# Kernel optimization log

Measured on AMD Instinct MI355X. Metric: run time of the kernel, lower is better.

Reference implementation:

```python
"""Hybrid streaming encoder trunk: one inference step over two groups of requests sharing the same weights.

Each of DEPTH layers applies:
  x += 0.5 * SwiGLU_1(RMSNorm(x))                         (macaron half-step FFN)
  u  = RMSNorm(x) @ w_in                                  (one combined projection, D_MODEL -> D_MIX)
  u[..., :512]  -> S5 head group (32 groups x 16 ch, 64-dim complex diagonal state each, ZOH, associative scan, GELU + GLU)
  u[..., 512:]  -> multi-scale pooling group (4 groups x 128 ch, trailing means over 2/4/8/16 frames minus self,
                   per-group linear map, per-channel scale)
  x += concat(RMSNorm(s5_out), RMSNorm(pool_out)) @ w_out (one output projection)
  x += 0.5 * SwiGLU_2(RMSNorm(x))
and a final RMSNorm.

Inputs:
  x_prompt       (BATCH, SEQ, D_MODEL)        first frames of new streams (positions 0..SEQ-1, no history)
  x_sample       (DEC_BATCH, DEC_SEQ, D_MODEL) next frames of running streams (positions PAST_LEN..)
  state_s5_re    (DEPTH, DEC_BATCH, S5_GROUPS, S5_STATE)  real part of carried S5 state
  state_s5_im    (DEPTH, DEC_BATCH, S5_GROUPS, S5_STATE)  imaginary part of carried S5 state
  state_pool     (DEPTH, DEC_BATCH, POOL_HIST, POOL_WIDTH) last POOL_HIST pooling-group inputs
  weights (stacked over DEPTH).

Returns the tuple
  (y_prompt      (BATCH, SEQ, D_MODEL),
   y_sample      (DEC_BATCH, DEC_SEQ, D_MODEL),
   new_s5_re_prompt (DEPTH, BATCH, S5_GROUPS, S5_STATE),
   new_s5_im_prompt (DEPTH, BATCH, S5_GROUPS, S5_STATE),
   new_pool_prompt  (DEPTH, BATCH, POOL_HIST, POOL_WIDTH),
   new_s5_re_sample (DEPTH, DEC_BATCH, S5_GROUPS, S5_STATE),
   new_s5_im_sample (DEPTH, DEC_BATCH, S5_GROUPS, S5_STATE),
   new_pool_sample  (DEPTH, DEC_BATCH, POOL_HIST, POOL_WIDTH))
"""
import math
import jax, jax.numpy as jnp
from jax import lax

D_MODEL = 1024
BATCH = 2
SEQ = 8192
DEPTH = 2
DEC_BATCH = 16
DEC_SEQ = 64

D_MIX = D_MODEL
S5_WIDTH = D_MIX // 2
S5_CH = 16
S5_GROUPS = S5_WIDTH // S5_CH
S5_STATE = 64
POOL_WIDTH = D_MIX - S5_WIDTH
POOL_WINDOWS = (2, 4, 8, 16)
POOL_GROUPS = len(POOL_WINDOWS)
POOL_CH = POOL_WIDTH // POOL_GROUPS
POOL_HIST = max(POOL_WINDOWS) - 1
D_FF = 2816
EPS = 1e-6
DT_MIN = 1e-3
DT_MAX = 1e-1


def rms_norm(x, g):
    xf = x.astype(jnp.float32)
    y = xf * lax.rsqrt(jnp.mean(xf * xf, axis=-1, keepdims=True) + EPS)
    return (y * g.astype(jnp.float32)).astype(x.dtype)


def swiglu(x, w_gate, w_up, w_down):
    return (jax.nn.silu(x @ w_gate) * (x @ w_up)) @ w_down


def complex_combine(e1, e2):
    a1r, a1i, b1r, b1i = e1
    a2r, a2i, b2r, b2i = e2
    ar = a1r * a2r - a1i * a2i
    ai = a1r * a2i + a1i * a2r
    br = a2r * b1r - a2i * b1i + b2r
    bi = a2r * b1i + a2i * b1r + b2i
    return (ar, ai, br, bi)


def s5_mixer(u, lam_re, lam_im, log_dt, b_re, b_im, c_re, c_im, d, w_glu, b_glu, h0_re, h0_im):
    bsz, length, _ = u.shape
    uf = u.astype(jnp.float32).reshape(bsz, length, S5_GROUPS, S5_CH)
    dt = jnp.exp(log_dt.astype(jnp.float32))[:, None]
    lr = lam_re.astype(jnp.float32)
    li = lam_im.astype(jnp.float32)
    mag = jnp.exp(lr * dt)
    ar = mag * jnp.cos(li * dt)
    ai = mag * jnp.sin(li * dt)
    den = lr * lr + li * li
    nr = ar - 1.0
    ni = ai
    kr = (nr * lr + ni * li) / den
    ki = (ni * lr - nr * li) / den
    br = b_re.astype(jnp.float32)
    bi = b_im.astype(jnp.float32)
    bbar_r = kr[..., None] * br - ki[..., None] * bi
    bbar_i = kr[..., None] * bi + ki[..., None] * br
    xr = jnp.einsum('blgh,gph->blgp', uf, bbar_r)
    xi = jnp.einsum('blgh,gph->blgp', uf, bbar_i)
    if h0_re is not None:
        h0r = h0_re.astype(jnp.float32)
        h0i = h0_im.astype(jnp.float32)
        xr = xr.at[:, 0].add(ar * h0r - ai * h0i)
        xi = xi.at[:, 0].add(ar * h0i + ai * h0r)
    a_r = jnp.broadcast_to(ar, (1, length, S5_GROUPS, S5_STATE))
    a_i = jnp.broadcast_to(ai, (1, length, S5_GROUPS, S5_STATE))
    _, _, hr, hi = lax.associative_scan(complex_combine, (a_r, a_i, xr, xi), axis=1)
    y = (jnp.einsum('blgp,ghp->blgh', hr, c_re.astype(jnp.float32))
         - jnp.einsum('blgp,ghp->blgh', hi, c_im.astype(jnp.float32))
         + d.astype(jnp.float32) * uf)
    g = jax.nn.gelu(y.reshape(bsz, length, S5_WIDTH))
    out = g * jax.nn.sigmoid(g @ w_glu.astype(jnp.float32) + b_glu.astype(jnp.float32))
    return out.astype(u.dtype), hr[:, -1], hi[:, -1]


def pool_mixer(v, w_pool, scale, hist):
    bsz, length, _ = v.shape
    vf = v.astype(jnp.float32)
    if hist is None:
        ext = jnp.pad(vf, ((0, 0), (POOL_HIST, 0), (0, 0)))
    else:
        ext = jnp.concatenate([hist.astype(jnp.float32), vf], axis=1)
    cs = jnp.cumsum(jnp.pad(ext, ((0, 0), (1, 0), (0, 0))), axis=1)
    t = jnp.arange(length, dtype=jnp.float32)[None, :, None]
    outs = []
    for gi, w in enumerate(POOL_WINDOWS):
        sl = slice(gi * POOL_CH, (gi + 1) * POOL_CH)
        win = (cs[:, POOL_HIST + 1:POOL_HIST + 1 + length, sl]
               - cs[:, POOL_HIST + 1 - w:POOL_HIST + 1 - w + length, sl])
        cnt = jnp.minimum(t + 1.0, float(w)) if hist is None else float(w)
        outs.append((win / cnt - vf[..., sl]) @ w_pool[gi].astype(jnp.float32))
    out = jnp.concatenate(outs, axis=-1) * scale.astype(jnp.float32)
    tail = ext[:, -POOL_HIST:]
    return out.astype(v.dtype), tail.astype(v.dtype)


def layer(x, lp, h0_re, h0_im, hist):
    x = x + 0.5 * swiglu(rms_norm(x, lp['n1']), lp['f1g'], lp['f1u'], lp['f1d'])
    u = rms_norm(x, lp['nm']) @ lp['w_in']
    s5_out, hr, hi = s5_mixer(u[..., :S5_WIDTH], lp['lre'], lp['lim'], lp['ldt'], lp['bre'], lp['bim'],
                              lp['cre'], lp['cim'], lp['d'], lp['wglu'], lp['bglu'], h0_re, h0_im)
    pool_out, tail = pool_mixer(u[..., S5_WIDTH:], lp['wpool'], lp['pscale'], hist)
    m = jnp.concatenate([rms_norm(s5_out, lp['gs5']), rms_norm(pool_out, lp['gpool'])], axis=-1)
    x = x + m @ lp['w_out']
    x = x + 0.5 * swiglu(rms_norm(x, lp['n2']), lp['f2g'], lp['f2u'], lp['f2d'])
    return x, hr.astype(x.dtype), hi.astype(x.dtype), tail


def setup_inputs(seed: int = 0) -> dict:
    key = jax.random.key(seed)
    ks = iter(jax.random.split(key, 40))
    f32 = jnp.float32

    def nrm(shape, scale):
        return jax.random.normal(next(ks), shape, f32) * scale

    def gain(shape):
        return 1.0 + nrm(shape, 0.02)

    n = jnp.arange(S5_STATE, dtype=f32)
    lam_re = -0.5 + nrm((DEPTH, S5_GROUPS, S5_STATE), 0.01)
    lam_im = math.pi * n[None, None, :] + nrm((DEPTH, S5_GROUPS, S5_STATE), 0.01)
    log_dt = jax.random.uniform(next(ks), (DEPTH, S5_GROUPS), f32, math.log(DT_MIN), math.log(DT_MAX))

    return {
        'x_prompt': nrm((BATCH, SEQ, D_MODEL), 1.0),
        'x_sample': nrm((DEC_BATCH, DEC_SEQ, D_MODEL), 1.0),
        'state_s5_re': nrm((DEPTH, DEC_BATCH, S5_GROUPS, S5_STATE), 0.3),
        'state_s5_im': nrm((DEPTH, DEC_BATCH, S5_GROUPS, S5_STATE), 0.3),
        'state_pool': nrm((DEPTH, DEC_BATCH, POOL_HIST, POOL_WIDTH), 1.0),
        'norm_ffn1': gain((DEPTH, D_MODEL)),
        'ffn1_w_gate': nrm((DEPTH, D_MODEL, D_FF), D_MODEL ** -0.5),
        'ffn1_w_up': nrm((DEPTH, D_MODEL, D_FF), D_MODEL ** -0.5),
        'ffn1_w_down': nrm((DEPTH, D_FF, D_MODEL), D_FF ** -0.5),
        'norm_mix': gain((DEPTH, D_MODEL)),
        'w_in': nrm((DEPTH, D_MODEL, D_MIX), D_MODEL ** -0.5),
        's5_lambda_re': lam_re,
        's5_lambda_im': lam_im,
        's5_log_dt': log_dt,
        's5_b_re': nrm((DEPTH, S5_GROUPS, S5_STATE, S5_CH), (2 * S5_CH) ** -0.5),
        's5_b_im': nrm((DEPTH, S5_GROUPS, S5_STATE, S5_CH), (2 * S5_CH) ** -0.5),
        's5_c_re': nrm((DEPTH, S5_GROUPS, S5_CH, S5_STATE), (2 * S5_STATE) ** -0.5 * 4.0),
        's5_c_im': nrm((DEPTH, S5_GROUPS, S5_CH, S5_STATE), (2 * S5_STATE) ** -0.5 * 4.0),
        's5_d': nrm((DEPTH, S5_GROUPS, S5_CH), 1.0),
        's5_w_glu': nrm((DEPTH, S5_WIDTH, S5_WIDTH), S5_WIDTH ** -0.5),
        's5_b_glu': nrm((DEPTH, S5_WIDTH), 0.02),
        'pool_w': nrm((DEPTH, POOL_GROUPS, POOL_CH, POOL_CH), POOL_CH ** -0.5),
        'pool_scale': gain((DEPTH, POOL_WIDTH)),
        'gn_s5': gain((DEPTH, S5_WIDTH)),
        'gn_pool': gain((DEPTH, POOL_WIDTH)),
        'w_out': nrm((DEPTH, D_MIX, D_MODEL), D_MIX ** -0.5),
        'norm_ffn2': gain((DEPTH, D_MODEL)),
        'ffn2_w_gate': nrm((DEPTH, D_MODEL, D_FF), D_MODEL ** -0.5),
        'ffn2_w_up': nrm((DEPTH, D_MODEL, D_FF), D_MODEL ** -0.5),
        'ffn2_w_down': nrm((DEPTH, D_FF, D_MODEL), D_FF ** -0.5),
        'norm_final': gain((D_MODEL,)),
    }


def reference(x_prompt, x_sample, state_s5_re, state_s5_im, state_pool,
              norm_ffn1, ffn1_w_gate, ffn1_w_up, ffn1_w_down,
              norm_mix, w_in, s5_lambda_re, s5_lambda_im, s5_log_dt,
              s5_b_re, s5_b_im, s5_c_re, s5_c_im, s5_d, s5_w_glu, s5_b_glu,
              pool_w, pool_scale, gn_s5, gn_pool, w_out,
              norm_ffn2, ffn2_w_gate, ffn2_w_up, ffn2_w_down, norm_final):
    xp = x_prompt
    xs = x_sample
    p_re, p_im, p_pool = [], [], []
    s_re, s_im, s_pool = [], [], []
    for l in range(DEPTH):
        lp = {
            'n1': norm_ffn1[l], 'f1g': ffn1_w_gate[l], 'f1u': ffn1_w_up[l], 'f1d': ffn1_w_down[l],
            'nm': norm_mix[l], 'w_in': w_in[l],
            'lre': s5_lambda_re[l], 'lim': s5_lambda_im[l], 'ldt': s5_log_dt[l],
            'bre': s5_b_re[l], 'bim': s5_b_im[l], 'cre': s5_c_re[l], 'cim': s5_c_im[l],
            'd': s5_d[l], 'wglu': s5_w_glu[l], 'bglu': s5_b_glu[l],
            'wpool': pool_w[l], 'pscale': pool_scale[l],
            'gs5': gn_s5[l], 'gpool': gn_pool[l], 'w_out': w_out[l],
            'n2': norm_ffn2[l], 'f2g': ffn2_w_gate[l], 'f2u': ffn2_w_up[l], 'f2d': ffn2_w_down[l],
        }
        xp, hr, hi, tail = layer(xp, lp, None, None, None)
        p_re.append(hr)
        p_im.append(hi)
        p_pool.append(tail)
        xs, hr, hi, tail = layer(xs, lp, state_s5_re[l], state_s5_im[l], state_pool[l])
        s_re.append(hr)
        s_im.append(hi)
        s_pool.append(tail)
    y_prompt = rms_norm(xp, norm_final)
    y_sample = rms_norm(xs, norm_final)
    return (y_prompt, y_sample,
            jnp.stack(p_re), jnp.stack(p_im), jnp.stack(p_pool),
            jnp.stack(s_re), jnp.stack(s_im), jnp.stack(s_pool))
```

## Files before the change

### kernel.hip

```cpp
#include <hip/hip_runtime.h>
#include <cstdio>
#include <cstdint>
#include <cmath>
#define DEFER_L1 600
#define XL_SEAMS 1
#define I8U 1
namespace pg8 {
__device__ __forceinline__ int fresh_lane() { int l; asm volatile("v_mbcnt_lo_u32_b32 %0, -1, 0\n\tv_mbcnt_hi_u32_b32 %0, -1, %0" : "=v"(l)); return l; }
__device__ __forceinline__ float shfl_xor_l(float v, int mask, int lane) { return __builtin_bit_cast(float, __builtin_amdgcn_ds_bpermute((lane ^ mask) << 2, __builtin_bit_cast(int, v))); }
#define PG8_LAS __attribute__((address_space(3)))
typedef unsigned short bf16_t;
typedef short bf16x8 __attribute__((ext_vector_type(8)));
typedef float f32x4 __attribute__((ext_vector_type(4)));
typedef int i32x4 __attribute__((ext_vector_type(4)));
typedef unsigned u32x4 __attribute__((ext_vector_type(4)));
typedef unsigned u32x2 __attribute__((ext_vector_type(2)));
constexpr int BM = 256, BK = 64, HALF = 128, HTB = HALF * BK * 2  , STAGE_BYTES = 8 * HTB, NXCD = 8, WGM = 4;

__host__ __device__ __forceinline__ int lds_byte(int r, int c) { const int st = (r >> 4) * 2 + (c >> 5), rr = r & 15, cc = c & 31, ob = rr * 64 + cc * 2; return st * 1024 + (ob ^ (((ob >> 9) & 1) << 5)); }
__host__ __device__ __forceinline__ void stage_rc(int b, int& R, int& C) { const int st = b / 1024, sb = b % 1024, swz = sb ^ (((sb >> 9) & 1) << 5); R = (st >> 1) * 16 + swz / 64; C = (st & 1) * 32 + (swz % 64) / 2; }
__host__ __device__ __forceinline__ int perm32(int rho) { const int n = rho >> 4, i = rho & 15; return 8 * (i >> 2) + 4 * n + (i & 3); }

struct Unit { int pm, pn, nt; };
struct Gemm { const bf16_t* A; const bf16_t* Bt; int K, lda, ldb, a_pn_off, xrow0; };

struct StaticOrder {
    int nM, nN, nwg, G, c, ntf;
    __host__ __device__ __forceinline__ void init(int M, int N, int K, int G_, int c_) { nM = M / BM; nN = N / BM; nwg = nM * nN; G = G_; c = c_; ntf = K / BK; }
    __host__ __device__ __forceinline__ Unit next(int i) const {
        Unit u; u.pm = 0; u.pn = 0; u.nt = 0;
        const long L = (long)i * G + c; if (c < 0 || L >= nwg) return u;
        int wgid = (int)L; { const int q = nwg / NXCD, r = nwg % NXCD, xcd = wgid % NXCD, off = wgid / NXCD; wgid = (xcd < r ? xcd * (q + 1) : r * (q + 1) + (xcd - r) * q) + off; }
        const int nig = WGM * nN, gid = wgid / nig, fm = gid * WGM, gsz = (nM - fm) < WGM ? (nM - fm) : WGM;
        u.pm = fm + ((wgid % nig) % gsz); u.pn = (wgid % nig) / gsz; u.nt = ntf; return u;
    }
};

constexpr int RS_ROWS = 272, RS_STRIDE = RS_ROWS + 256;
template <int NP> __device__ __forceinline__ void rs_table(PG8_LAS float* rt, int row0, int xrow0, int tid);
template <bool RIDER, class Epi, class Sched>
__device__ __forceinline__ void gemm_phase(PG8_LAS unsigned char* lds, const int tid, const int wid, const Gemm g, const Sched& S, const Epi& E) {
    const int lane = tid & 63, wr = wid >> 2, wc = wid & 3, fr = lane & 15, fq = lane >> 4;
    unsigned voffA[2], voffB[2];
#pragma unroll
    for (int i = 0; i < 2; ++i) { int R, C; stage_rc(tid * 16 + i * 8192, R, C); const int Rb = Epi::PERM ? ((R & ~31) + perm32(R & 31)) : R;
        voffA[i] = (unsigned)(R * g.lda + C) * 2u; voffB[i] = (unsigned)(Rb * g.ldb + C) * 2u; }
    const size_t kstep = (size_t)(BK * 2);
    const size_t hstepA = (size_t)HALF * g.lda * 2, hstepB = (size_t)HALF * g.ldb * 2;
    const size_t tstepA = 2 * hstepA, tstepB = 2 * hstepB;
    const size_t pnoffA = (size_t)g.a_pn_off * 2;
    const unsigned ldsw = (unsigned)wid * 1024u;
    const int aoff = lds_byte(wr * 64 + fr, fq * 8), boff = lds_byte(wc * 32 + fr, fq * 8);
    unsigned voffX = 0; const int xoff = lds_byte(fr, fq * 8);
    if (RIDER) { int R, C; stage_rc((wid * 16 + (lane & 15)) * 16, R, C); voffX = (unsigned)(R * g.lda + C) * 2u; }
    static_assert(!RIDER || Epi::PERM, "rider phases use the permuted column order");
    PG8_LAS float* rtab = (PG8_LAS float*)(lds + STAGE_BYTES + 4096 + 1024);
#define PG8_SA(b, h) (((b) * 2 + (h)) * HTB)
#define PG8_SB(b, h) ((4 + (b) * 2 + (h)) * HTB)
#define PG8_STAGE_(bufoff, gbase, voff, aux) do { _Pragma("unroll") for (int _i = 0; _i < 2; ++_i) \
        __builtin_amdgcn_global_load_lds((const unsigned*)((const char*)(gbase) + (voff)[_i]), (PG8_LAS unsigned*)(lds + (bufoff) + ldsw + _i * 8192), 16, 0, aux); } while (0)
#define PG8_STAGE(bufoff, gbase, voff) PG8_STAGE_(bufoff, gbase, voff, 0)
#define PG8_STAGEA(bufoff, gbase, voff) PG8_STAGE_(bufoff, gbase, voff, Epi::A_AUX)
#define PG8_LDA(dst, b, h) do { _Pragma("unroll") for (int m = 0; m < 4; ++m) _Pragma("unroll") for (int k = 0; k < 2; ++k) dst[m][k] = *(const PG8_LAS bf16x8*)(lds + PG8_SA(b, h) + aoff + m * 2048 + k * 1024); } while (0)
#define PG8_LDB(dst, b, h) do { _Pragma("unroll") for (int n = 0; n < 2; ++n) _Pragma("unroll") for (int k = 0; k < 2; ++k) dst[n][k] = *(const PG8_LAS bf16x8*)(lds + PG8_SB(b, h) + boff + n * 2048 + k * 1024); } while (0)
#define PG8_MMA(ai, bj, At, Bt) do { __builtin_amdgcn_s_setprio(1); _Pragma("unroll") for (int m = 0; m < 4; ++m) _Pragma("unroll") for (int n = 0; n < 2; ++n) _Pragma("unroll") for (int k = 0; k < 2; ++k) \
        { if constexpr (Epi::I8) acc[ai][bj][m][n] = __builtin_bit_cast(f32x4, __builtin_amdgcn_mfma_i32_16x16x64_i8(__builtin_bit_cast(i32x4, Bt[n][k]), __builtin_bit_cast(i32x4, At[m][k]), __builtin_bit_cast(i32x4, acc[ai][bj][m][n]), 0, 0, 0)); \
          else acc[ai][bj][m][n] = __builtin_amdgcn_mfma_f32_16x16x32_bf16(Bt[n][k], At[m][k], acc[ai][bj][m][n], 0, 0, 0); } __builtin_amdgcn_s_setprio(0); } while (0)
#define PG8_STAGEX(b, gbase) do { if (RIDER) { if (lane < 16) __builtin_amdgcn_global_load_lds((const unsigned*)((const char*)(gbase) + voffX), (PG8_LAS unsigned*)(lds + STAGE_BYTES + (b) * 2048 + wid * 256), 16, 0, 0); } } while (0)
#define PG8_LDX(b) do { if (RIDER) { _Pragma("unroll") for (int k = 0; k < 2; ++k) Ax[k] = *(const PG8_LAS bf16x8*)(lds + STAGE_BYTES + (b) * 2048 + xoff + k * 1024); } } while (0)
#define PG8_MMAX() do { if (RIDER) { __builtin_amdgcn_s_setprio(1); if (wr == 0) { _Pragma("unroll") for (int n = 0; n < 2; ++n) _Pragma("unroll") for (int k = 0; k < 2; ++k) accx[n] = __builtin_amdgcn_mfma_f32_16x16x32_bf16(B0[n][k], Ax[k], accx[n], 0, 0, 0); } \
        else { _Pragma("unroll") for (int n = 0; n < 2; ++n) _Pragma("unroll") for (int k = 0; k < 2; ++k) accx[n] = __builtin_amdgcn_mfma_f32_16x16x32_bf16(B1[n][k], Ax[k], accx[n], 0, 0, 0); } __builtin_amdgcn_s_setprio(0); } } while (0)
#define PG8_WV(n, nr) do { if (RIDER) PG8_WAIT_V(nr); else PG8_WAIT_V(n); } while (0)
#define PG8_WAIT_V(n) asm volatile("s_waitcnt vmcnt(" #n ")" ::: "memory")
#define PG8_WAIT_L(n) asm volatile("s_waitcnt lgkmcnt(" #n ")" ::: "memory")
#define PG8_BAR __builtin_amdgcn_s_barrier()
#define PG8_SCHED __builtin_amdgcn_sched_barrier(0)
    Unit cur = S.next(0), nxt; int ui = 0;
    if (cur.nt == 0) return;
    f32x4 acc[2][2][4][2];
#pragma unroll
    for (int a = 0; a < 2; ++a)
#pragma unroll
        for (int b = 0; b < 2; ++b)
#pragma unroll
            for (int m = 0; m < 4; ++m)
#pragma unroll
                for (int n = 0; n < 2; ++n) acc[a][b][m][n] = (f32x4){0.f, 0.f, 0.f, 0.f};
    bf16x8 At[4][2], B0[2][2], B1[2][2], Ax[2]; f32x4 accx[2] = {{0.f, 0.f, 0.f, 0.f}, {0.f, 0.f, 0.f, 0.f}};
    const size_t xstep = (size_t)16 * g.lda * 2;
    const char* cA = (const char*)g.A + (size_t)cur.pm * tstepA + (size_t)cur.pn * pnoffA; const char* cB = (const char*)g.Bt + (size_t)cur.pn * tstepB;
    const char* cX = (const char*)g.A + (size_t)g.xrow0 * g.lda * 2 + (size_t)cur.pm * xstep + (size_t)cur.pn * pnoffA;
    PG8_STAGE(PG8_SB(0, 0), cB, voffB); PG8_STAGE(PG8_SB(0, 1), cB + hstepB, voffB); PG8_STAGEA(PG8_SA(0, 0), cA, voffA); PG8_STAGEX(0, cX); PG8_STAGEA(PG8_SA(0, 1), cA + hstepA, voffA);
    if constexpr (Epi::RS_NP != 0) {
        for (int i = 0; i < 8; ++i) { const Unit uu = S.next(i); if (uu.nt == 0) break; E.table(rtab + i * RS_STRIDE, uu.pm * BM, RIDER ? g.xrow0 + 16 * uu.pm : -1, tid, uu.pn); }
    }
    if (wr == 1) PG8_BAR;
    PG8_WAIT_V(2); PG8_BAR;
    PG8_STAGE(PG8_SB(1, 0), cB + kstep, voffB); PG8_STAGEA(PG8_SA(1, 0), cA + kstep, voffA); PG8_STAGE(PG8_SB(1, 1), cB + hstepB + kstep, voffB); PG8_STAGEX(1, cX + kstep);
    PG8_WV(6, 7); PG8_BAR;
    for (;;) {
        nxt = S.next(ui + 1); const bool has_next = nxt.nt != 0;
        const char* nA = has_next ? (const char*)g.A + (size_t)nxt.pm * tstepA + (size_t)nxt.pn * pnoffA : cA; const char* nB = has_next ? (const char*)g.Bt + (size_t)nxt.pn * tstepB : cB;
        const char* nX = has_next ? (const char*)g.A + (size_t)g.xrow0 * g.lda * 2 + (size_t)nxt.pm * xstep + (size_t)nxt.pn * pnoffA : cX;
        const int nt = cur.nt;
        for (int t = 0; t < nt; t += 2) {
            const bool last = (t == nt - 2);
            const char* a1 = cA + (size_t)(t + 1) * kstep;
            const char* a2 = last ? nA : cA + (size_t)(t + 2) * kstep; const char* b2 = last ? nB : cB + (size_t)(t + 2) * kstep;
            const char* a3 = a2 + kstep; const char* b3 = b2 + kstep;
            const char* x2 = last ? nX : cX + (size_t)(t + 2) * kstep; const char* x3 = x2 + kstep;
            if constexpr (Epi::MID != 0) { if (t == Epi::MID) { const int ln_ = fresh_lane(); E.mid(acc, accx, cur, wr, ln_ & 15, ln_ >> 4, ln_); } }
            PG8_LDB(B0, 0, 0); PG8_LDB(B1, 0, 1); PG8_SCHED; PG8_LDA(At, 0, 0); PG8_LDX(0); PG8_STAGEA(PG8_SA(1, 1), a1 + hstepA, voffA);
            PG8_WV(8, 9); PG8_WAIT_L(0); PG8_BAR; PG8_MMA(0, 0, At, B0); PG8_MMA(0, 1, At, B1); PG8_MMAX(); PG8_BAR; PG8_SCHED;
            PG8_LDA(At, 0, 1); PG8_STAGE(PG8_SB(0, 0), b2, voffB); PG8_STAGE(PG8_SB(0, 1), b2 + hstepB, voffB); PG8_STAGEA(PG8_SA(0, 0), a2, voffA); PG8_STAGEX(0, x2);
            PG8_WV(8, 9); PG8_WAIT_L(0); PG8_BAR; PG8_MMA(1, 0, At, B0); PG8_MMA(1, 1, At, B1); PG8_BAR; PG8_SCHED;
            PG8_LDB(B0, 1, 0); PG8_LDB(B1, 1, 1); PG8_SCHED; PG8_LDA(At, 1, 0); PG8_LDX(1); PG8_STAGEA(PG8_SA(0, 1), a2 + hstepA, voffA);
            PG8_WV(8, 9); PG8_WAIT_L(0); PG8_BAR; PG8_MMA(0, 0, At, B0); PG8_MMA(0, 1, At, B1); PG8_MMAX(); PG8_BAR; PG8_SCHED;
            PG8_LDA(At, 1, 1); PG8_STAGE(PG8_SB(1, 0), b3, voffB); PG8_STAGE(PG8_SB(1, 1), b3 + hstepB, voffB); PG8_STAGEA(PG8_SA(1, 0), a3, voffA); PG8_STAGEX(1, x3);
            PG8_WV(8, 9); PG8_WAIT_L(0); PG8_BAR; PG8_MMA(1, 0, At, B0); PG8_MMA(1, 1, At, B1); PG8_BAR; PG8_SCHED;
        }
        if (wr == 0) PG8_BAR;
        { const int ln_ = fresh_lane(); E(acc, accx, cur, wr, wc, ln_ & 15, ln_ >> 4, ln_, rtab + (ui & 7) * RS_STRIDE); }
        if (!has_next) break;
#pragma unroll
        for (int a = 0; a < 2; ++a)
#pragma unroll
            for (int b = 0; b < 2; ++b)
#pragma unroll
                for (int m = 0; m < 4; ++m)
#pragma unroll
                    for (int n = 0; n < 2; ++n) acc[a][b][m][n] = (f32x4){0.f, 0.f, 0.f, 0.f};
        accx[0] = (f32x4){0.f, 0.f, 0.f, 0.f}; accx[1] = (f32x4){0.f, 0.f, 0.f, 0.f};
        cur = nxt; cA = nA; cB = nB; cX = nX; ++ui;
        if (wr == 1) PG8_BAR;
    }
    PG8_WAIT_V(0);
    PG8_BAR;
#undef PG8_SA
#undef PG8_SB
#undef PG8_STAGE
#undef PG8_STAGE_
#undef PG8_STAGEA
#undef PG8_LDA
#undef PG8_LDB
#undef PG8_MMA
#undef PG8_STAGEX
#undef PG8_LDX
#undef PG8_MMAX
#undef PG8_WV
#undef PG8_WAIT_V
#undef PG8_WAIT_L
#undef PG8_BAR
#undef PG8_SCHED
}
}
constexpr int D = 1024, FF = 2816, DEPTH = 2;
constexpr int PB = 2, PL = 8192, SB = 16, SL = 64;
constexpr int MP = PB * PL, MS = SB * SL, M = MP + MS;
constexpr int G = 32, P = 64, H = 16, SW = 512, PW = 512, HIST = 15;
constexpr int NSC = M / 32;
constexpr float EPS = 1e-6f;

constexpr size_t MiB = 1u << 20;
constexpr size_t WS_CTL = 0, CTL_ZERO_BYTES = 192 * 1024;
constexpr size_t WS_TAB = 1 * MiB;
constexpr size_t TAB_A = 0, TAB_A32 = 32 * 1024, TAB_BB = 64 * 1024, TAB_C = TAB_BB + 256 * 1024;
constexpr size_t WS_W = 2 * MiB, W_LAYER = 38 * MiB;
constexpr size_t W_UP1 = 0, W_DN1 = 11 * MiB, W_UP2 = W_DN1 + 11 * MiB / 2, W_DN2 = W_UP2 + 11 * MiB, W_IN = W_DN2 + 11 * MiB / 2, W_OUT = W_IN + 2 * MiB, W_GLU = W_OUT + 2 * MiB, W_POOL = W_GLU + MiB / 2;
static_assert(W_POOL + MiB / 4 <= W_LAYER, "weight map");
constexpr size_t WS_XB = WS_W + 2 * W_LAYER;
constexpr size_t WS_SSQ = WS_XB + 34 * MiB;
constexpr size_t WS_SSQS = WS_SSQ + (size_t)M * 32 * 4, WS_SSQP = WS_SSQS + (size_t)M * 16 * 4;
constexpr size_t WS_E = WS_SSQ + 5 * MiB;
constexpr size_t E_BYTES = (size_t)NSC * G * P * 4;
constexpr size_t WS_PRE = WS_E + 17 * MiB;
constexpr size_t WS_H = WS_PRE + 17 * MiB;
constexpr size_t WS_U = WS_H, WS_GB = WS_H + 34 * MiB, WS_MC = WS_H + 51 * MiB;
constexpr size_t WS_END = WS_H + (size_t)M * FF * 2;
static_assert(WS_END <= 256 * MiB && WS_MC + 34 * MiB <= WS_END, "workspace map");
#if defined(I8U)
constexpr bool I8U_ON = true;
#else
constexpr bool I8U_ON = false;
#endif
constexpr size_t WS_XQ = WS_PRE, WS_QSA = WS_SSQ + 4 * MiB + MiB / 2, WS_QSB = WS_QSA + 128 * 1024;
static_assert(WS_SSQP + (size_t)M * 16 * 4 <= WS_QSA && WS_QSB + (size_t)M * 4 <= WS_E, "QS map");
constexpr size_t WS_CMAX = 64 * 1024;
constexpr float QCLIP = 6.0f, QCLIP0 = 5.0f;
struct Args { const float* in[31]; float* out; unsigned char* ws; int ph_lo, ph_hi; };
typedef const __attribute__((address_space(4))) Args* KArgsPtr;
__device__ __forceinline__ const Args& kargs() { KArgsPtr kp = (KArgsPtr)__builtin_amdgcn_kernarg_segment_ptr(); asm volatile("" : "+s"(kp)); return *(const Args*)kp; }
#ifndef A_AUX_RES
#define A_AUX_RES 0
#endif
namespace pg8 {
__device__ __forceinline__ unsigned cvt_pk_bf16(float lo, float hi) { unsigned r; asm volatile("v_cvt_pk_bf16_f32 %0, %1, %2" : "=v"(r) : "v"(lo), "v"(hi)); return r; }
__device__ __forceinline__ float bf_lo(unsigned w) { return __uint_as_float(w << 16); }
__device__ __forceinline__ float bf_hi(unsigned w) { return __uint_as_float(w & 0xffff0000u); }
__device__ __forceinline__ float fast_sigmoid(float v) { return __builtin_amdgcn_rcpf(1.0f + __builtin_amdgcn_exp2f(-1.4426950408889634f * v)); }
__device__ __forceinline__ void unpack8(float (&o)[8], const u32x4 w) { o[0] = bf_lo(w.x); o[1] = bf_hi(w.x); o[2] = bf_lo(w.y); o[3] = bf_hi(w.y); o[4] = bf_lo(w.z); o[5] = bf_hi(w.z); o[6] = bf_lo(w.w); o[7] = bf_hi(w.w); }
__device__ __forceinline__ u32x4 pack8(const float (&o)[8]) { u32x4 w; w.x = cvt_pk_bf16(o[0], o[1]); w.y = cvt_pk_bf16(o[2], o[3]); w.z = cvt_pk_bf16(o[4], o[5]); w.w = cvt_pk_bf16(o[6], o[7]); return w; }
__device__ __forceinline__ float ssq8(const u32x4 w) { float q[8]; unpack8(q, w); float s = 0.f;
#pragma unroll
    for (int e = 0; e < 8; ++e) s += q[e] * q[e];
    return s; }

__device__ __forceinline__ unsigned q8_pack4(float a, float b, float c, float d) {
    const float M_ = 12582912.0f;
    const unsigned b0 = __float_as_uint(__builtin_amdgcn_fmed3f(a, -127.f, 127.f) + M_), b1 = __float_as_uint(__builtin_amdgcn_fmed3f(b, -127.f, 127.f) + M_);
    const unsigned b2 = __float_as_uint(__builtin_amdgcn_fmed3f(c, -127.f, 127.f) + M_), b3 = __float_as_uint(__builtin_amdgcn_fmed3f(d, -127.f, 127.f) + M_);
    return __builtin_amdgcn_perm(b1, b0, 0x0c0c0400u) | __builtin_amdgcn_perm(b3, b2, 0x04000c0cu);
}
template <int NP>
__device__ __forceinline__ float row_rstd1(const float* ssq, int row, int fq, float inv_w, int lane) {
    const float* p = ssq + (size_t)row * NP + (NP / 4) * fq; float s;
    if (NP == 32) { const f32x4 a = *(const f32x4*)p, b = *(const f32x4*)(p + 4); s = ((a[0] + a[1]) + (a[2] + a[3])) + ((b[0] + b[1]) + (b[2] + b[3])); }
    else { const f32x4 a = *(const f32x4*)p; s = (a[0] + a[1]) + (a[2] + a[3]); }
    s += shfl_xor_l(s, 16, lane); s += shfl_xor_l(s, 32, lane);
    return __builtin_amdgcn_rsqf(s * inv_w + EPS);
}
template <int NP>
__device__ __forceinline__ void row_rstd(float (&rs)[2][4], const float* ssq, int row0, int fq, float inv_w, int lane) {
    float part[2][4];
#pragma unroll
    for (int ai = 0; ai < 2; ++ai)
#pragma unroll
        for (int m = 0; m < 4; ++m) { const float* p = ssq + (size_t)(row0 + ai * HALF + m * 16) * NP + (NP / 4) * fq;
            if (NP == 32) { const f32x4 a = *(const f32x4*)p, b = *(const f32x4*)(p + 4); part[ai][m] = ((a[0] + a[1]) + (a[2] + a[3])) + ((b[0] + b[1]) + (b[2] + b[3])); }
            else { const f32x4 a = *(const f32x4*)p; part[ai][m] = (a[0] + a[1]) + (a[2] + a[3]); } }
#pragma unroll
    for (int ai = 0; ai < 2; ++ai)
#pragma unroll
        for (int m = 0; m < 4; ++m) { float s = part[ai][m]; s += shfl_xor_l(s, 16, lane); s += shfl_xor_l(s, 32, lane); rs[ai][m] = __builtin_amdgcn_rsqf(s * inv_w + EPS); }
}
template <int NP, int QIN, int QOUT>
__device__ __forceinline__ void rs_table_q(PG8_LAS float* rt, int row0, int xrow0, int tid, bool qout_on) {
    unsigned char* ws = kargs().ws; const float* ssq = (const float*)(ws + WS_SSQ); const int lane = tid & 63, r = tid >> 1, hf = tid & 1;
    const float* qin = (const float*)(ws + (QIN == 1 ? WS_QSA : WS_QSB)); float* qout = (float*)(ws + (QOUT == 1 ? WS_QSA : WS_QSB));
#pragma unroll
    for (int part = 0; part < 2; ++part) {
        if (part == 1 && !(xrow0 >= 0 && tid < 32)) break;
        const int row = (part == 0 ? row0 : xrow0) + r;
        const f32x4* p = (const f32x4*)(ssq + (size_t)row * NP + hf * (NP / 2)); float s = 0.f;
#pragma unroll
        for (int j = 0; j < NP / 8; ++j) { const f32x4 a = p[j]; s += (a[0] + a[1]) + (a[2] + a[3]); }
        s += shfl_xor_l(s, 1, lane);
        if (hf == 0) { const float rv = __builtin_amdgcn_rsqf(s * (1.0f / D) + EPS); float v = rv;
            if (QIN) v = rv * qin[row] * (1.0f / 127.0f);
            if (QOUT != 0 && qout_on) qout[row] = (QCLIP / 127.0f) * __builtin_amdgcn_rcpf(rv);
            rt[(part == 0 ? 0 : BM) + r] = v; }
    }
}
template <int NP> __device__ __forceinline__ void rs_table(PG8_LAS float* rt, int row0, int xrow0, int tid) { rs_table_q<NP, 0, 0>(rt, row0, xrow0, tid, false); }
template <int QX>
__device__ __forceinline__ void qi_table(PG8_LAS float* rt, int row0, int xrow0, int tid) {
    const float* qs = (const float*)(kargs().ws + (QX == 1 ? WS_QSA : WS_QSB));
    if (tid < BM) rt[tid] = __builtin_amdgcn_rcpf(qs[row0 + tid]);
    else if (xrow0 >= 0 && tid < BM + 16) rt[tid] = __builtin_amdgcn_rcpf(qs[xrow0 + tid - BM]);
}
template <int NP>
__device__ __forceinline__ void put_ssq(float* ssq, int row, int pn, int wc, int h, bool rider, float s, int fq, int lane) {
    s += shfl_xor_l(s, 16, lane); s += shfl_xor_l(s, 32, lane);
    if (fq == 0) { float* p = ssq + (size_t)row * NP + pn * 8 + wc; if (rider) p[h * 4] = s; else { p[0] = s; p[4] = 0.f; } }
}

template <int F>
struct EpiUp {
    int l;
    static constexpr bool PERM = true, I8 = I8U_ON; static constexpr int MID = 0, A_AUX = 0, RS_NP = 32;
    __device__ __forceinline__ void table(PG8_LAS float* rt, int row0, int xrow0, int tid, int pn) const {
        if constexpr (I8) { rs_table_q<32, (F == 0 ? 2 : 1), (F == 1 ? 2 : 0)>(rt, row0, xrow0, tid, l + 1 < DEPTH);
            if (tid < 256) rt[RS_ROWS + tid] = __uint_as_float(((const unsigned*)(kargs().ws + WS_CMAX))[(l * 2 + F) * 2 * FF + (tid >> 7) * FF + pn * HALF + (tid & 127)]); }
        else rs_table<32>(rt, row0, xrow0, tid); }
    static __device__ __forceinline__ float af(float v) { if constexpr (I8) return (float)__builtin_bit_cast(int, v); else return v; }
    __device__ __forceinline__ void operator()(const f32x4 (&acc)[2][2][4][2], const f32x4 (&accx)[2], const Unit& u, int wr, int wc, int fr, int fq, int lane, const PG8_LAS float* rt) const {
        unsigned char* ws = kargs().ws; bf16_t* Hout = (bf16_t*)(ws + WS_H);
        const int row0 = u.pm * BM + wr * 64 + fr, col0 = u.pn * HALF + wc * 32 + 8 * fq;
        float rs[2][4];
#pragma unroll
        for (int ai = 0; ai < 2; ++ai)
#pragma unroll
            for (int m = 0; m < 4; ++m) rs[ai][m] = rt[ai * HALF + wr * 64 + m * 16 + fr];
        typedef float f32x2 __attribute__((ext_vector_type(2)));
        f32x2 cg[4], cu[4];
        if constexpr (I8) { const PG8_LAS f32x4* cp = (const PG8_LAS f32x4*)(rt + RS_ROWS + wc * 32 + 8 * fq); const f32x4 a0 = cp[0], a1 = cp[1], b0 = cp[32], b1 = cp[33];
            cg[0] = (f32x2){a0[0], a0[1]}; cg[1] = (f32x2){a0[2], a0[3]}; cg[2] = (f32x2){a1[0], a1[1]}; cg[3] = (f32x2){a1[2], a1[3]};
            cu[0] = (f32x2){b0[0], b0[1]}; cu[1] = (f32x2){b0[2], b0[3]}; cu[2] = (f32x2){b1[0], b1[1]}; cu[3] = (f32x2){b1[2], b1[3]}; }
#pragma unroll
        for (int ai = 0; ai < 2; ++ai)
#pragma unroll
            for (int m = 0; m < 4; ++m) { const float r = rs[ai][m], rn = -1.4426950408889634f * r, r2 = r * r; u32x4 w;
#pragma unroll
                for (int n = 0; n < 2; ++n)
#pragma unroll
                    for (int hh = 0; hh < 2; ++hh) { f32x2 gg = {af(acc[ai][0][m][n][2 * hh]), af(acc[ai][0][m][n][2 * hh + 1])}, uu = {af(acc[ai][1][m][n][2 * hh]), af(acc[ai][1][m][n][2 * hh + 1])};
                        if constexpr (I8) { gg = gg * cg[n * 2 + hh]; uu = uu * cu[n * 2 + hh]; }
                        const f32x2 t = gg * rn; f32x2 ex; ex.x = __builtin_amdgcn_exp2f(t.x); ex.y = __builtin_amdgcn_exp2f(t.y);
                        const f32x2 dn = ex + 1.0f; f32x2 rc; rc.x = __builtin_amdgcn_rcpf(dn.x); rc.y = __builtin_amdgcn_rcpf(dn.y);
                        const f32x2 hv = ((gg * uu) * r2) * rc; const unsigned pk = cvt_pk_bf16(hv.x, hv.y);
                        if (n == 0 && hh == 0) w.x = pk; else if (n == 0) w.y = pk; else if (hh == 0) w.z = pk; else w.w = pk; }
                *(u32x4*)(Hout + (size_t)(row0 + ai * HALF + m * 16) * FF + col0) = w; }
    }
};

template <bool ROWALPHA, int MIDK, int QX>
struct EpiRes {
    static constexpr bool PERM = true, I8 = false; static constexpr int MID = MIDK, A_AUX = A_AUX_RES, RS_NP = QX ? 32 : 0;
    __device__ __forceinline__ void table(PG8_LAS float* rt, int row0, int xrow0, int tid, int) const { if constexpr (QX != 0) qi_table<QX>(rt, row0, xrow0, tid); }
    float alpha;
    __device__ __forceinline__ void mid(f32x4 (&acc)[2][2][4][2], f32x4 (&accx)[2], const Unit& u, int wr, int fr, int fq, int lane) const {
        unsigned char* ws = kargs().ws; const float* ssqA = (const float*)(ws + WS_SSQS); const float* ssqB = (const float*)(ws + WS_SSQP);
        const int row0 = u.pm * BM + wr * 64 + fr;
        float ra[2][4], rb[2][4]; row_rstd<16>(ra, ssqA, row0, fq, 1.0f / SW, lane); row_rstd<16>(rb, ssqB, row0, fq, 1.0f / PW, lane);
#pragma unroll
        for (int ai = 0; ai < 2; ++ai)
#pragma unroll
            for (int m = 0; m < 4; ++m) { const float q = ra[ai][m] / rb[ai][m];
#pragma unroll
                for (int bj = 0; bj < 2; ++bj)
#pragma unroll
                    for (int n = 0; n < 2; ++n) acc[ai][bj][m][n] = acc[ai][bj][m][n] * q; }
        const int xrow = MP + 16 * u.pm + fr; const float qx = row_rstd1<16>(ssqA, xrow, fq, 1.0f / SW, lane) / row_rstd1<16>(ssqB, xrow, fq, 1.0f / PW, lane);
        accx[0] = accx[0] * qx; accx[1] = accx[1] * qx;
    }
    __device__ __forceinline__ void operator()(const f32x4 (&acc)[2][2][4][2], const f32x4 (&accx)[2], const Unit& u, int wr, int wc, int fr, int fq, int lane, const PG8_LAS float* rt) const {
        unsigned char* ws = kargs().ws; bf16_t* XB = (bf16_t*)(ws + WS_XB); float* ssq_out = (float*)(ws + WS_SSQ); const float* ssqB = (const float*)(ws + WS_SSQP);
        const int row0 = u.pm * BM + wr * 64 + fr, col0 = u.pn * BM + wc * 32 + 8 * fq;
        float al[2][4];
        if (ROWALPHA) row_rstd<16>(al, ssqB, row0, fq, 1.0f / PW, lane);
#pragma unroll
        for (int ai = 0; ai < 2; ++ai)
#pragma unroll
            for (int m = 0; m < 4; ++m) { const int row = row0 + ai * HALF + m * 16; const float a = ROWALPHA ? al[ai][m] * alpha : alpha; float s = 0.f;
                bf16_t* br = XB + (size_t)row * D + col0;
#pragma unroll
                for (int bj = 0; bj < 2; ++bj) { float xv[8], o[8]; unpack8(xv, *(const u32x4*)(br + bj * HALF));
#pragma unroll
                    for (int n = 0; n < 2; ++n)
#pragma unroll
                        for (int e = 0; e < 4; ++e) o[n * 4 + e] = xv[n * 4 + e] + acc[ai][bj][m][n][e] * a;
                    *(u32x4*)(br + bj * HALF) = pack8(o);
                    if constexpr (QX != 0) { const float qi = rt[ai * HALF + wr * 64 + m * 16 + fr];
                        *(u32x2*)(ws + WS_XQ + (size_t)row * D + col0 + bj * HALF) = (u32x2){q8_pack4(o[0] * qi, o[1] * qi, o[2] * qi, o[3] * qi), q8_pack4(o[4] * qi, o[5] * qi, o[6] * qi, o[7] * qi)}; }
#pragma unroll
                    for (int e = 0; e < 8; ++e) s += o[e] * o[e]; }
                put_ssq<32>(ssq_out, row, u.pn, wc, 0, false, s, fq, lane);
                }
        {
            const int row = MP + 16 * u.pm + fr; const float a = ROWALPHA ? row_rstd1<16>(ssqB, row, fq, 1.0f / PW, lane) * alpha : alpha;
            bf16_t* br = XB + (size_t)row * D + col0 + wr * HALF; float xv[8], o[8]; unpack8(xv, *(const u32x4*)br);
#pragma unroll
            for (int n = 0; n < 2; ++n)
#pragma unroll
                for (int e = 0; e < 4; ++e) o[n * 4 + e] = xv[n * 4 + e] + accx[n][e] * a;
            *(u32x4*)br = pack8(o); float s = 0.f;
            if constexpr (QX != 0) { const float qi = rt[BM + fr];
                *(u32x2*)(ws + WS_XQ + (size_t)row * D + col0 + wr * HALF) = (u32x2){q8_pack4(o[0] * qi, o[1] * qi, o[2] * qi, o[3] * qi), q8_pack4(o[4] * qi, o[5] * qi, o[6] * qi, o[7] * qi)}; }
#pragma unroll
            for (int e = 0; e < 8; ++e) s += o[e] * o[e];
            put_ssq<32>(ssq_out, row, u.pn, wc, wr, true, s, fq, lane);
        }
    }
};

struct EpiIn {
    static constexpr bool PERM = true, I8 = false; static constexpr int MID = 0, A_AUX = 0, RS_NP = 32;
    __device__ __forceinline__ void table(PG8_LAS float* rt, int row0, int xrow0, int tid, int) const { rs_table_q<32, 0, (I8U_ON ? 1 : 0)>(rt, row0, xrow0, tid, true); }
    __device__ __forceinline__ void operator()(const f32x4 (&acc)[2][2][4][2], const f32x4 (&accx)[2], const Unit& u, int wr, int wc, int fr, int fq, int lane, const PG8_LAS float* rt) const {
        unsigned char* ws = kargs().ws; bf16_t* U = (bf16_t*)(ws + WS_U);
        const int row0 = u.pm * BM + wr * 64 + fr, col0 = u.pn * BM + wc * 32 + 8 * fq;
        float rs[2][4];
#pragma unroll
        for (int ai = 0; ai < 2; ++ai)
#pragma unroll
            for (int m = 0; m < 4; ++m) rs[ai][m] = rt[ai * HALF + wr * 64 + m * 16 + fr];
#pragma unroll
        for (int ai = 0; ai < 2; ++ai)
#pragma unroll
            for (int m = 0; m < 4; ++m) { bf16_t* ur = U + (size_t)(row0 + ai * HALF + m * 16) * D + col0; const float r = rs[ai][m];
#pragma unroll
                for (int bj = 0; bj < 2; ++bj) { float o[8];
#pragma unroll
                    for (int n = 0; n < 2; ++n)
#pragma unroll
                        for (int e = 0; e < 4; ++e) o[n * 4 + e] = acc[ai][bj][m][n][e] * r;
                    *(u32x4*)(ur + bj * HALF) = pack8(o); } }
        { const int row = MP + 16 * u.pm + fr; const float r = rt[BM + fr]; float o[8];
#pragma unroll
          for (int n = 0; n < 2; ++n)
#pragma unroll
              for (int e = 0; e < 4; ++e) o[n * 4 + e] = accx[n][e] * r;
          *(u32x4*)(U + (size_t)row * D + col0 + wr * HALF) = pack8(o); }
    }
};

template <int MODE>
struct EpiMix {
    static constexpr bool PERM = true, I8 = false; static constexpr int MID = 0, A_AUX = 0, RS_NP = 0;
    __device__ __forceinline__ void table(PG8_LAS float*, int, int, int, int) const {}
    int l;
    __device__ __forceinline__ u32x4 one(const f32x4 a0, const f32x4 a1, const f32x4 v0, const f32x4 v1, const bf16_t* gp) const {
        float o[8];
        if (MODE == 0) { float gg[8]; unpack8(gg, *(const u32x4*)gp);
#pragma unroll
            for (int e = 0; e < 4; ++e) { o[e] = gg[e] * fast_sigmoid(a0[e] + v0[e]); o[4 + e] = gg[4 + e] * fast_sigmoid(a1[e] + v1[e]); } }
        else {
#pragma unroll
            for (int e = 0; e < 4; ++e) { o[e] = a0[e] * v0[e]; o[4 + e] = a1[e] * v1[e]; } }
        return pack8(o);
    }
    __device__ __forceinline__ void operator()(const f32x4 (&acc)[2][2][4][2], const f32x4 (&accx)[2], const Unit& u, int wr, int wc, int fr, int fq, int lane, const PG8_LAS float* rt) const {
        const Args& ka = kargs(); unsigned char* ws = ka.ws; bf16_t* MC = (bf16_t*)(ws + WS_MC) + (MODE == 1 ? SW : 0); const bf16_t* Gb = (const bf16_t*)(ws + WS_GB);
        const float* vec = (MODE == 0 ? ka.in[20] : ka.in[22]) + l * 512; float* ssq_out = (float*)(ws + (MODE == 0 ? WS_SSQS : WS_SSQP));
        const int row0 = u.pm * BM + wr * 64 + fr, col0 = u.pn * BM + wc * 32 + 8 * fq;
        f32x4 vv[2][2];
#pragma unroll
        for (int bj = 0; bj < 2; ++bj)
#pragma unroll
            for (int n = 0; n < 2; ++n) vv[bj][n] = *(const f32x4*)(vec + col0 + bj * HALF + 4 * n);
#pragma unroll
        for (int ai = 0; ai < 2; ++ai)
#pragma unroll
            for (int m = 0; m < 4; ++m) { const int row = row0 + ai * HALF + m * 16; float s = 0.f;
#pragma unroll
                for (int bj = 0; bj < 2; ++bj) { const u32x4 w = one(acc[ai][bj][m][0], acc[ai][bj][m][1], vv[bj][0], vv[bj][1], Gb + (size_t)row * SW + col0 + bj * HALF);
                    *(u32x4*)(MC + (size_t)row * D + col0 + bj * HALF) = w; s += ssq8(w); }
                put_ssq<16>(ssq_out, row, u.pn, wc, 0, false, s, fq, lane);
                }
        { const int row = MP + 16 * u.pm + fr; const int c = col0 + wr * HALF;
          const u32x4 w = one(accx[0], accx[1], wr ? vv[1][0] : vv[0][0], wr ? vv[1][1] : vv[0][1], Gb + (size_t)row * SW + c);
          *(u32x4*)(MC + (size_t)row * D + c) = w; put_ssq<16>(ssq_out, row, u.pn, wc, wr, true, ssq8(w), fq, lane); }
    }
};
}
constexpr int RING_BYTES = 131072, RIDER_BYTES = 4096, LDSCTL_OFF = RING_BYTES + RIDER_BYTES, LDS_BYTES = 155648;

typedef unsigned short bf16;
#define LAS __attribute__((address_space(3)))
typedef unsigned v4u __attribute__((ext_vector_type(4)));
typedef unsigned v2u __attribute__((ext_vector_type(2)));
typedef float f32x4 __attribute__((ext_vector_type(4)));
typedef float f32x2 __attribute__((ext_vector_type(2)));
#define LDS_WAIT() asm volatile("s_waitcnt lgkmcnt(0)" ::: "memory")
__device__ __forceinline__ unsigned f2bf(float f) { unsigned u = __builtin_bit_cast(unsigned, f); return (u + 0x7fffu + ((u >> 16) & 1u)) >> 16; }
__device__ __forceinline__ unsigned pk2(float lo, float hi) { return f2bf(lo) | (f2bf(hi) << 16); }

#define XB_TMO      128
#define XB_XCNT(j)  (256  + 64 * (j))
#define XB_XSUB(j)  (1280 + 64 * (j))
#define XB_XGEN(j)  (2304 + 64 * (j))
#define XB_TOP      3328
#define XB_TOPGEN   3392
#define XCD_BAR_WORDS 3456
#define XB_SPIN_CAP (1u << 18)
__device__ __forceinline__ unsigned xb_ld(unsigned* p)              { return __hip_atomic_load(p, __ATOMIC_RELAXED, __HIP_MEMORY_SCOPE_AGENT); }
__device__ __forceinline__ unsigned xb_add(unsigned* p, unsigned v) { return __hip_atomic_fetch_add(p, v, __ATOMIC_RELAXED, __HIP_MEMORY_SCOPE_AGENT); }
__device__ __forceinline__ unsigned xb_xcc_id() { return (unsigned)__builtin_amdgcn_s_getreg((3 << 11) | 20) & 0xFu; }
#define XB_SPIN(cond, bar) do { unsigned _sp = 0; while (cond) { __builtin_amdgcn_s_sleep(1); \
    if ((++_sp & 255u) == 0u) { if (xb_ld(&(bar)[XB_TMO])) break; if (_sp > XB_SPIN_CAP) { atomicAdd(&(bar)[XB_TMO], 1u); break; } } } } while (0)
struct XcdBarrier { unsigned* bar; unsigned x; volatile LAS unsigned* st; };
__device__ __forceinline__ XcdBarrier xcd_barrier_post(unsigned* bar, volatile LAS unsigned* st) {
    XcdBarrier b; b.bar = bar; b.x = xb_xcc_id(); b.st = st;
    if (threadIdx.x == 0) (void)xb_add(&bar[XB_XCNT(b.x)], 1u);
    return b;
}
__device__ __forceinline__ void xcd_barrier_complete(unsigned* bar, unsigned x, unsigned& nloc, unsigned& nx) {
    const unsigned Gd = gridDim.x * gridDim.y * gridDim.z;
    unsigned sum, cnt, mine, sp = 0u;
    for (;;) {
        sum = 0u; cnt = 0u; mine = 0u;
#pragma unroll
        for (unsigned j = 0; j < 16; ++j) { const unsigned c = xb_ld(&bar[XB_XCNT(j)]); sum += c; cnt += (c > 0u) ? 1u : 0u; mine = (j == x) ? c : mine; }
        if (sum == Gd) break;
        __builtin_amdgcn_s_sleep(1);
        if ((++sp & 255u) == 0u) { if (xb_ld(&bar[XB_TMO])) break; if (sp > XB_SPIN_CAP) { atomicAdd(&bar[XB_TMO], 1u); break; } }
    }
    nloc = mine > 0u ? mine : 1u; nx = cnt > 0u ? cnt : 1u;
}
__device__ __attribute__((noinline)) void xcd_barrier_fn(unsigned* bar, unsigned x, volatile LAS unsigned* st) {
    asm volatile("s_waitcnt vmcnt(0)" ::: "memory");
    __syncthreads();
    if (threadIdx.x == 0) {
        __builtin_amdgcn_s_waitcnt(0);
        unsigned nloc = st[0], nx = st[1]; const unsigned ep = st[2];
        if (nloc == 0u) { xcd_barrier_complete(bar, x, nloc, nx); st[0] = nloc; st[1] = nx; }
        st[2] = ep + 1u;
        const unsigned old = xb_add(&bar[XB_XSUB(x)], 1u);
        if (old + 1u == (ep + 1u) * nloc) {
            __builtin_amdgcn_fence(__ATOMIC_RELEASE, "agent");
            asm volatile("s_waitcnt vmcnt(0)" ::: "memory");
            const unsigned og = xb_add(&bar[XB_TOP], 1u);
            if (og + 1u == (ep + 1u) * nx) xb_add(&bar[XB_TOPGEN], 1u);
        }
        XB_SPIN(xb_ld(&bar[XB_TOPGEN]) <= ep, bar);
        __builtin_amdgcn_fence(__ATOMIC_ACQUIRE, "agent");
        asm volatile("s_waitcnt vmcnt(0)" ::: "memory");
    }
    __syncthreads();
}

#define XL_TAB   7000
#define XL_CNT(x) (7424 + 64 * (x))
__device__ __attribute__((noinline)) void xl_barrier_fn(unsigned* ctl, volatile LAS unsigned* st) {
    asm volatile("s_waitcnt vmcnt(0)" ::: "memory");
    __syncthreads();
    if (threadIdx.x == 0) {
        const unsigned ep = st[5]; st[5] = ep + 1u; const unsigned nl = gridDim.x / 8u; unsigned* cnt = ctl + XL_CNT(blockIdx.x & 7u);
        xb_add(cnt, 1u);
        XB_SPIN(xb_ld(cnt) < (ep + 1u) * nl, ctl);
        __builtin_amdgcn_fence(__ATOMIC_ACQUIRE, "agent");
        asm volatile("s_waitcnt vmcnt(0)" ::: "memory");
    }
    __syncthreads();
}
__device__ __forceinline__ void xl_census(unsigned* ctl, volatile LAS unsigned* st) {
    const int t = threadIdx.x; int ok = 1;
    if (t < (int)gridDim.x) ok = xb_ld(ctl + XL_TAB + t) == xb_ld(ctl + XL_TAB + (t & 7));
    if (t < 8 && t > 0) { for (int j = 0; j < t; ++j) ok = ok && (xb_ld(ctl + XL_TAB + t) != xb_ld(ctl + XL_TAB + j)); }
    const int all = __syncthreads_and(ok && (gridDim.x % 8u == 0u));
#if defined(XL_FORCE_OFF)
    if (t == 0) st[4] = 0u; (void)all;
#else
    if (t == 0) st[4] = all ? 1u : 0u;
#endif
    __syncthreads();
}

struct Frame {
    LAS unsigned char* lds; int tid, lane, wave, gw, NGW;
    float* out; unsigned char* ws;
};
__device__ __forceinline__ float wave_sum(float v, int lane) {
#pragma unroll
    for (int o = 1; o < 64; o <<= 1) v += pg8::shfl_xor_l(v, o, lane);
    return v;
}
constexpr int P0_PITCH = 144, P0_SCR = 64 * P0_PITCH;
struct P0Item { const float* W; const float* gain; bf16* WT; int N, ldt, k0; const unsigned* cmax; };
constexpr int P0_PER_LAYER = 6 * 704 + 2 * 256 + 64 + 16, P0_ITEMS = DEPTH * P0_PER_LAYER;
__device__ __forceinline__ P0Item p0_decode(const Args& A, unsigned char* ws, int it) {
    const int l = it / P0_PER_LAYER; int r = it % P0_PER_LAYER; bf16* wl = (bf16*)(ws + WS_W + (size_t)l * W_LAYER);
    const float* W; const float* g = nullptr; const float* ghi = nullptr; bf16* WT; int K, N, ldt, mode = 0, roff = 0, dk0 = 0, wmi = -1;
    if (r < 704) { W = A.in[6] + (size_t)l * D * FF; K = D; N = FF; g = A.in[5] + l * D; WT = wl + W_UP1 / 2; ldt = D; mode = 1; wmi = l * 2; }
    else if ((r -= 704) < 704) { W = A.in[7] + (size_t)l * D * FF; K = D; N = FF; g = A.in[5] + l * D; WT = wl + W_UP1 / 2; ldt = D; mode = 2; wmi = l * 2; }
    else if ((r -= 704) < 704) { W = A.in[8] + (size_t)l * FF * D; K = FF; N = D; WT = wl + W_DN1 / 2; ldt = FF; }
    else if ((r -= 704) < 704) { W = A.in[27] + (size_t)l * D * FF; K = D; N = FF; g = A.in[26] + l * D; WT = wl + W_UP2 / 2; ldt = D; mode = 1; wmi = l * 2 + 1; }
    else if ((r -= 704) < 704) { W = A.in[28] + (size_t)l * D * FF; K = D; N = FF; g = A.in[26] + l * D; WT = wl + W_UP2 / 2; ldt = D; mode = 2; wmi = l * 2 + 1; }
    else if ((r -= 704) < 704) { W = A.in[29] + (size_t)l * FF * D; K = FF; N = D; WT = wl + W_DN2 / 2; ldt = FF; }
    else if ((r -= 704) < 256) { W = A.in[10] + (size_t)l * D * D; K = D; N = D; g = A.in[9] + l * D; WT = wl + W_IN / 2; ldt = D; }
    else if ((r -= 256) < 256) { W = A.in[25] + (size_t)l * D * D; K = D; N = D; g = A.in[23] + l * SW; ghi = A.in[24] + l * PW; WT = wl + W_OUT / 2; ldt = D; }
    else if ((r -= 256) < 64) { W = A.in[19] + (size_t)l * SW * SW; K = SW; N = SW; WT = wl + W_GLU / 2; ldt = SW; }
    else { r -= 64; const int gi = r >> 2; r &= 3; W = A.in[21] + ((size_t)l * 4 + gi) * 128 * 128; K = 128; N = 128; WT = wl + W_POOL / 2; ldt = 256; roff = gi * 128; dk0 = (gi & 1) * 128; }
    (void)K; const int nblk = N / 64, kb = r / nblk, nb = r % nblk, k0 = 64 * kb, n0 = 64 * nb;
    const int dr = mode == 0 ? n0 : ((n0 >> 7) * 256 + (n0 & 127) + (mode == 2 ? 128 : 0));
    P0Item I; I.W = W + (size_t)k0 * N + n0; I.gain = g ? ((ghi && k0 >= 512) ? ghi + (k0 - 512) : g + k0) : nullptr; I.WT = WT + (size_t)(roff + dr) * ldt + dk0 + k0; I.N = N; I.ldt = ldt; I.k0 = k0; I.cmax = nullptr;
    if (I8U_ON && wmi >= 0) { I.WT = (bf16*)((unsigned char*)WT + (size_t)dr * D + k0); I.cmax = (const unsigned*)(ws + WS_CMAX) + wmi * 2 * FF + (mode == 2 ? FF : 0) + n0; }
    return I;
}
__device__ __forceinline__ void p0_load(const P0Item& I, f32x4 (&r0)[8], f32x4 (&r1)[8], int lane) {
    const int q = lane & 15, kp = lane >> 4;
#pragma unroll
    for (int s = 0; s < 8; ++s) { const float* wp = I.W + (size_t)(8 * s + 2 * kp) * I.N + 4 * q; r0[s] = __builtin_nontemporal_load((const f32x4*)wp); r1[s] = __builtin_nontemporal_load((const f32x4*)(wp + I.N)); }
}
__device__ __forceinline__ void p0_finish(const P0Item& I, const f32x4 (&r0)[8], const f32x4 (&r1)[8], LAS unsigned char* scr, int lane) {
    const int q = lane & 15, kp = lane >> 4;
    if (I8U_ON && I.cmax != nullptr) {
        const float M_ = 12582912.0f; float qj[4];
#pragma unroll
        for (int j = 0; j < 4; ++j) qj[j] = 127.0f / fmaxf(__uint_as_float(I.cmax[4 * q + j]), 1e-30f);
#pragma unroll
        for (int s = 0; s < 8; ++s) { const float g0 = I.gain[8 * s + 2 * kp], g1 = I.gain[8 * s + 2 * kp + 1];
#pragma unroll
            for (int j = 0; j < 4; ++j) { const unsigned b0 = __float_as_uint(__builtin_amdgcn_fmed3f(r0[s][j] * g0 * qj[j], -127.f, 127.f) + M_), b1 = __float_as_uint(__builtin_amdgcn_fmed3f(r1[s][j] * g1 * qj[j], -127.f, 127.f) + M_);
                *(LAS unsigned short*)(scr + (4 * q + j) * 80 + 8 * s + 2 * kp) = (unsigned short)((b0 & 0xffu) | ((b1 & 0xffu) << 8)); } }
        LDS_WAIT(); asm volatile("" ::: "memory");
#pragma unroll
        for (int i = 0; i < 4; ++i) { const int n = i * 16 + (lane >> 2), c = lane & 3; const v4u o = *(const LAS v4u*)(scr + n * 80 + c * 16);
            *(v4u*)((unsigned char*)I.WT + (size_t)n * D + 16 * c) = o; }
        LDS_WAIT(); asm volatile("" ::: "memory");
        return;
    }
#pragma unroll
    for (int s = 0; s < 8; ++s) { float g0 = 1.f, g1 = 1.f; if (I.gain) { g0 = I.gain[8 * s + 2 * kp]; g1 = I.gain[8 * s + 2 * kp + 1]; }
#pragma unroll
        for (int j = 0; j < 4; ++j) *(LAS unsigned*)(scr + (4 * q + j) * P0_PITCH + (4 * s + kp) * 4) = pg8::cvt_pk_bf16(r0[s][j] * g0, r1[s][j] * g1); }
    LDS_WAIT(); asm volatile("" ::: "memory");
    const int c = lane & 7;
#pragma unroll
    for (int i = 0; i < 8; ++i) { const int n = i * 8 + (lane >> 3); const v4u o = *(const LAS v4u*)(scr + n * P0_PITCH + c * 16);
        *(v4u*)(I.WT + (size_t)n * I.ldt + 8 * c) = o; }
    LDS_WAIT(); asm volatile("" ::: "memory");
}
__device__ __forceinline__ void init_row(const Frame& F, const float* src, bf16* xb, float* ssq, unsigned* xq, float* qs) {
    const f32x4* xr = (const f32x4*)src + F.lane; f32x4 v[4]; float s = 0.f; v2u w[4];
#pragma unroll
    for (int j = 0; j < 4; ++j) v[j] = __builtin_nontemporal_load(xr + 64 * j);
#pragma unroll
    for (int j = 0; j < 4; ++j) { w[j].x = pg8::cvt_pk_bf16(v[j].x, v[j].y); w[j].y = pg8::cvt_pk_bf16(v[j].z, v[j].w);
        const float a = pg8::bf_lo(w[j].x), b = pg8::bf_hi(w[j].x), c = pg8::bf_lo(w[j].y), d = pg8::bf_hi(w[j].y); s += (a * a + b * b) + (c * c + d * d); }
    s = wave_sum(s, F.lane);
#pragma unroll
    for (int j = 0; j < 4; ++j) ((v2u*)xb + F.lane)[64 * j] = w[j];
    if (F.lane < 32) ssq[F.lane] = F.lane == 0 ? s : 0.f;
    if (I8U_ON) { const float rv = __builtin_amdgcn_rsqf(s * (1.0f / D) + EPS), qi = rv * (127.0f / QCLIP0);
#pragma unroll
        for (int j = 0; j < 4; ++j) xq[F.lane + 64 * j] = pg8::q8_pack4(v[j].x * qi, v[j].y * qi, v[j].z * qi, v[j].w * qi);
        if (F.lane == 0) *qs = (QCLIP0 / 127.0f) * __builtin_amdgcn_rcpf(rv); }
}
struct S5Coef { float ar, ai, kr, ki; };
__device__ __forceinline__ S5Coef s5_coef(const Args& A, int l, int g, int p) {
    const float dt = expf(A.in[13][l * G + g]), lr = A.in[11][(l * G + g) * P + p], li = A.in[12][(l * G + g) * P + p];
    const float mag = expf(lr * dt); S5Coef c; c.ar = mag * cosf(li * dt); c.ai = mag * sinf(li * dt);
    const float den = lr * lr + li * li, nr = c.ar - 1.0f, ni = c.ai; c.kr = (nr * lr + ni * li) / den; c.ki = (ni * lr - nr * li) / den; return c;
}
typedef short bf16x8_t __attribute__((ext_vector_type(8)));
typedef float f32x16 __attribute__((ext_vector_type(16)));
constexpr int TR_PITCH = 272;
__device__ __forceinline__ float gelu_fast(float y) { const float z = 0.7978845608028654f * (y + 0.044715f * y * y * y); return y * __builtin_amdgcn_rcpf(1.0f + __builtin_amdgcn_exp2f(-2.0f * 1.4426950408889634f * z)); }

struct S5Tab { bf16x8_t tbb[4]; f32x2 a0, a1; bf16x8_t tc[4]; f32x4 dv; };
struct S5In { bf16x8_t af[2]; float hr0, hi0, hr1, hi1; v2u uw[2][2]; };
template <bool FINAL>
__device__ __forceinline__ void s5_load_tab(S5Tab& T, const Frame& F, const Args& A, const int l, const int g) {
    const unsigned char* tab = F.ws + WS_TAB; const int lane = F.lane, sg = lane & 31;
#pragma unroll
    for (int j = 0; j < 4; ++j) T.tbb[j] = ((const bf16x8_t*)(tab + TAB_BB))[((l * G + g) * 4 + j) * 64 + lane];
    T.a0 = ((const f32x2*)(tab + TAB_A))[(l * G + g) * P + sg]; T.a1 = ((const f32x2*)(tab + TAB_A))[(l * G + g) * P + sg + 32];
    if (FINAL) {
#pragma unroll
        for (int s = 0; s < 4; ++s) T.tc[s] = ((const bf16x8_t*)(tab + TAB_C))[((l * G + g) * 4 + s) * 64 + lane];
        T.dv = *(const f32x4*)(A.in[18] + (l * G + g) * H + 4 * (lane >> 4));
    }
}
template <bool FINAL>
__device__ __forceinline__ void s5_load_in(S5In& I, const Frame& F, const int row0, const int g) {
    const int lane = F.lane, sg = lane & 31, hf = lane >> 5, r = lane & 31;
    const bf16* up = (const bf16*)(F.ws + WS_U) + (size_t)(row0 + 32 * ((r >> 2) & 1) + (r & 3) + 4 * (r >> 3)) * D + g * H + 8 * hf;
    I.af[0] = *(const bf16x8_t*)up; I.af[1] = *(const bf16x8_t*)(up + (size_t)16 * D);
    I.hr0 = 0.f; I.hi0 = 0.f; I.hr1 = 0.f; I.hi1 = 0.f;
    if (FINAL) { const float* hinr = (const float*)(F.ws + WS_E + 2 * E_BYTES); const float* hini = (const float*)(F.ws + WS_E + 3 * E_BYTES);
        const size_t o = ((size_t)(row0 / 32 + hf) * G + g) * P + sg; I.hr0 = hinr[o]; I.hi0 = hini[o]; I.hr1 = hinr[o + 32]; I.hi1 = hini[o + 32];
        const int fr = lane & 15, fq = lane >> 4;
#pragma unroll
        for (int i = 0; i < 2; ++i)
#pragma unroll
            for (int rt = 0; rt < 2; ++rt) I.uw[i][rt] = *(const v2u*)((const bf16*)(F.ws + WS_U) + (size_t)(row0 + 32 * rt + 16 * i + fr) * D + g * H + 4 * fq); }
}
template <bool FINAL>
__device__ __forceinline__ void s5_unit(const Frame& F, const S5Tab& T, const S5In& I, const int row0, const int g, LAS unsigned char* tr) {
    const int lane = F.lane, sg = lane & 31, hf = lane >> 5;
    float hr0 = I.hr0, hi0 = I.hi0, hr1 = I.hr1, hi1 = I.hi1; const f32x2 a0 = T.a0, a1 = T.a1;
#pragma unroll
    for (int i = 0; i < 2; ++i) {
        const f32x16 z = {0.f, 0.f, 0.f, 0.f, 0.f, 0.f, 0.f, 0.f, 0.f, 0.f, 0.f, 0.f, 0.f, 0.f, 0.f, 0.f};
        const f32x16 x0 = __builtin_amdgcn_mfma_f32_32x32x16_bf16(I.af[i], T.tbb[0], z, 0, 0, 0);
        const f32x16 x1 = __builtin_amdgcn_mfma_f32_32x32x16_bf16(I.af[i], T.tbb[1], z, 0, 0, 0);
        const f32x16 x2 = __builtin_amdgcn_mfma_f32_32x32x16_bf16(I.af[i], T.tbb[2], z, 0, 0, 0);
        const f32x16 x3 = __builtin_amdgcn_mfma_f32_32x32x16_bf16(I.af[i], T.tbb[3], z, 0, 0, 0);
#pragma unroll
        for (int t = 0; t < 16; ++t) {
            const float n0r = __builtin_fmaf(-a0.y, hi0, __builtin_fmaf(a0.x, hr0, x0[t])), n0i = __builtin_fmaf(a0.y, hr0, __builtin_fmaf(a0.x, hi0, x2[t]));
            const float n1r = __builtin_fmaf(-a1.y, hi1, __builtin_fmaf(a1.x, hr1, x1[t])), n1i = __builtin_fmaf(a1.y, hr1, __builtin_fmaf(a1.x, hi1, x3[t]));
            hr0 = n0r; hi0 = n0i; hr1 = n1r; hi1 = n1i;
            if (FINAL) { v2u w; w.x = pg8::cvt_pk_bf16(hr0, hi0); w.y = pg8::cvt_pk_bf16(hr1, hi1); *(LAS v2u*)(tr + (hf * 16 + t) * TR_PITCH + 8 * sg) = w; }
        }
        if (FINAL) {
            const int fr = lane & 15, fq = lane >> 4;
#pragma unroll
            for (int rt = 0; rt < 2; ++rt) {
                f32x4 acc = {0.f, 0.f, 0.f, 0.f};
#pragma unroll
                for (int s = 0; s < 4; ++s) { const bf16x8_t hb = *(const LAS bf16x8_t*)(tr + (rt * 16 + fr) * TR_PITCH + s * 64 + fq * 16);
                    acc = __builtin_amdgcn_mfma_f32_16x16x32_bf16(T.tc[s], hb, acc, 0, 0, 0); }
                const int trow = row0 + 32 * rt + 16 * i + fr;
                const v2u uw = I.uw[i][rt];
                const float uv[4] = {pg8::bf_lo(uw.x), pg8::bf_hi(uw.x), pg8::bf_lo(uw.y), pg8::bf_hi(uw.y)};
                float y[4];
#pragma unroll
                for (int e = 0; e < 4; ++e) y[e] = gelu_fast(acc[e] + T.dv[e] * uv[e]);
                v2u w; w.x = pg8::cvt_pk_bf16(y[0], y[1]); w.y = pg8::cvt_pk_bf16(y[2], y[3]);
                *(v2u*)((bf16*)(F.ws + WS_GB) + (size_t)trow * SW + g * H + 4 * fq) = w;
            }
            asm volatile("s_waitcnt lgkmcnt(0)" ::: "memory");
        }
    }
    if (!FINAL) {
        float* er = (float*)(F.ws + WS_E); float* ei = (float*)(F.ws + WS_E + E_BYTES);
        const size_t o = ((size_t)(row0 / 32 + hf) * G + g) * P + sg; er[o] = hr0; ei[o] = hi0; er[o + 32] = hr1; ei[o + 32] = hi1;
    }
}
__device__ __forceinline__ int s5_chunk_of(int lu, int x) { const int cl = lu / G; return cl < 32 ? 32 * x + cl : MP / 64 + 2 * x + (cl - 32); }
template <bool FINAL>
__device__ __forceinline__ void s5_units(const Frame& F, const Args& A, const int l, LAS unsigned char* tr) {
    constexpr int NUL = 34 * G;
    const int x = blockIdx.x & 7, lw = (blockIdx.x >> 3) * 8 + F.wave, nlw = (gridDim.x >> 3) * 8;
    int it = lw; if (it >= NUL) return;
    S5Tab T; int gl = it % G; s5_load_tab<FINAL>(T, F, A, l, gl);
    S5In cur; s5_load_in<FINAL>(cur, F, s5_chunk_of(it, x) * 64, gl);
    for (;;) {
        const int nx = it + nlw; S5In nxt = cur; const int gn = nx % G;
        if (nx < NUL) s5_load_in<FINAL>(nxt, F, s5_chunk_of(nx, x) * 64, gn);
        s5_unit<FINAL>(F, T, cur, s5_chunk_of(it, x) * 64, gl, tr);
        if (nx >= NUL) break;
        if (gn != gl) { s5_load_tab<FINAL>(T, F, A, l, gn); gl = gn; }
        cur = nxt; it = nx;
    }
}

template <int W>
__device__ __forceinline__ void pool_unit(const Frame& F, const float* hist, const int sc, const int grp) {
    const int rowb = sc * 32, c = grp * 128 + 2 * F.lane; const bool prompt = rowb < MP;
    const int t0 = prompt ? (rowb & (PL - 1)) : ((rowb - MP) & (SL - 1)), strm = prompt ? 0 : (rowb - MP) / SL;
    const bf16* ucol = (const bf16*)(F.ws + WS_U) + (size_t)rowb * D + SW + c; bf16* pcol = (bf16*)(F.ws + WS_PRE) + (size_t)rowb * PW + c;
    f32x2 v[31 + W];
    if (t0 == 0) {
#pragma unroll
        for (int dt = -(W - 1); dt < 0; ++dt) v[dt + W - 1] = prompt ? (f32x2){0.f, 0.f} : *(const f32x2*)(hist + ((size_t)strm * HIST + (HIST + dt)) * PW + c);
    } else {
#pragma unroll
        for (int dt = -(W - 1); dt < 0; ++dt) { const unsigned w = *(const unsigned*)(ucol + (ptrdiff_t)dt * D); v[dt + W - 1] = (f32x2){pg8::bf_lo(w), pg8::bf_hi(w)}; }
    }
#pragma unroll
    for (int dt = 0; dt < 32; ++dt) { const unsigned w = *(const unsigned*)(ucol + (size_t)dt * D); v[dt + W - 1] = (f32x2){pg8::bf_lo(w), pg8::bf_hi(w)}; }
    f32x2 s = {0.f, 0.f};
#pragma unroll
    for (int j = 0; j < W - 1; ++j) s += v[j];
    const bool head = prompt && t0 == 0;
#pragma unroll
    for (int dt = 0; dt < 32; ++dt) {
        s += v[dt + W - 1];
        const float inv = head ? 1.0f / (float)(dt + 1 < W ? dt + 1 : W) : 1.0f / (float)W;
        const f32x2 pre = s * inv - v[dt + W - 1];
        *(unsigned*)(pcol + (size_t)dt * PW) = pg8::cvt_pk_bf16(pre.x, pre.y);
        s -= v[dt];
    }
}

template <int PART>
__device__ __forceinline__ void phase_m1(const Frame& F, const Args& A, const int l) {
    if (PART & 1) s5_units<false>(F, A, l, nullptr);
    if (!(PART & 2)) return;
    const float* hist = A.in[4] + (size_t)l * SB * HIST * PW;
    for (int it = F.gw; it < NSC * 4; it += F.NGW) {
        const int sc = it >> 2, grp = it & 3;
        if (grp == 0) pool_unit<2>(F, hist, sc, 0); else if (grp == 1) pool_unit<4>(F, hist, sc, 1); else if (grp == 2) pool_unit<8>(F, hist, sc, 2); else pool_unit<16>(F, hist, sc, 3);
    }
    float* tail_p = F.out + (size_t)M * D + 2 * DEPTH * PB * G * P + (size_t)l * PB * HIST * PW;
    float* tail_s = F.out + (size_t)M * D + 2 * DEPTH * PB * G * P + DEPTH * PB * HIST * PW + 2 * DEPTH * SB * G * P + (size_t)l * SB * HIST * PW;
    for (int it = F.gw; it < (PB + SB) * HIST; it += F.NGW) {
        const int strm = it / HIST, k = it % HIST; const bool prompt = strm < PB;
        const int row = prompt ? strm * PL + PL - HIST + k : MP + (strm - PB) * SL + SL - HIST + k;
        const v4u w = *((const v4u*)((const bf16*)(F.ws + WS_U) + (size_t)row * D + SW) + F.lane);
        f32x4* dst = (f32x4*)((prompt ? tail_p + (size_t)strm * HIST * PW : tail_s + (size_t)(strm - PB) * HIST * PW) + (size_t)k * PW) + 2 * F.lane;
        dst[0] = (f32x4){pg8::bf_lo(w.x), pg8::bf_hi(w.x), pg8::bf_lo(w.y), pg8::bf_hi(w.y)}; dst[1] = (f32x4){pg8::bf_lo(w.z), pg8::bf_hi(w.z), pg8::bf_lo(w.w), pg8::bf_hi(w.w)};
    }
}

__device__ __forceinline__ void phase_m2(const Frame& F, const Args& A, const int l, const int bid) {
    phase_m1<2>(F, A, l);
    const float* er = (const float*)(F.ws + WS_E); const float* ei = (const float*)(F.ws + WS_E + E_BYTES);
    float* hinr = (float*)(F.ws + WS_E + 2 * E_BYTES); float* hini = (float*)(F.ws + WS_E + 3 * E_BYTES);
    const unsigned char* tab = F.ws + WS_TAB;
    float* o_re_p = F.out + (size_t)M * D, *o_im_p = o_re_p + DEPTH * PB * G * P;
    float* o_re_s = o_im_p + DEPTH * PB * G * P + DEPTH * PB * HIST * PW, *o_im_s = o_re_s + DEPTH * SB * G * P;
    if (bid < 128) {
        const int b = bid >> 6, gp = (bid & 63) * 32 + (F.tid & 31), seg = F.tid >> 5;
        const f32x2 a32 = ((const f32x2*)(tab + TAB_A32))[l * G * P + gp];
        const size_t base = ((size_t)b * 256 + seg * 16) * (G * P) + gp;
        float e_r[16], e_i[16];
#pragma unroll
        for (int c = 0; c < 16; ++c) { e_r[c] = er[base + (size_t)c * (G * P)]; e_i[c] = ei[base + (size_t)c * (G * P)]; }
        float hr = 0.f, hi = 0.f;
#pragma unroll
        for (int c = 0; c < 16; ++c) { const float nr = a32.x * hr - a32.y * hi + e_r[c], ni = a32.x * hi + a32.y * hr + e_i[c]; hr = nr; hi = ni; }
        LAS f32x2* sf = (LAS f32x2*)F.lds;
        sf[seg * 32 + (F.tid & 31)] = (f32x2){hr, hi};
        float pr = a32.x, pi = a32.y;
#pragma unroll
        for (int s = 0; s < 4; ++s) { const float nr = pr * pr - pi * pi, ni = 2.0f * pr * pi; pr = nr; pi = ni; }
        __syncthreads();
        hr = 0.f; hi = 0.f;
        for (int s = 0; s < seg; ++s) { const f32x2 f = sf[s * 32 + (F.tid & 31)]; const float nr = pr * hr - pi * hi + f.x, ni = pr * hi + pi * hr + f.y; hr = nr; hi = ni; }
#pragma unroll
        for (int c = 0; c < 16; ++c) { hinr[base + (size_t)c * (G * P)] = hr; hini[base + (size_t)c * (G * P)] = hi;
            const float nr = a32.x * hr - a32.y * hi + e_r[c], ni = a32.x * hi + a32.y * hr + e_i[c]; hr = nr; hi = ni; }
        if (seg == 15) { o_re_p[((size_t)l * PB + b) * (G * P) + gp] = hr; o_im_p[((size_t)l * PB + b) * (G * P) + gp] = hi; }
        __syncthreads();
    } else {
        for (int i = (bid - 128) * 512 + F.tid; i < SB * G * P; i += 128 * 512) {
            const int s = i / (G * P), gp = i % (G * P);
            const f32x2 a32 = ((const f32x2*)(tab + TAB_A32))[l * G * P + gp];
            float hr = A.in[2][((size_t)l * SB + s) * (G * P) + gp], hi = A.in[3][((size_t)l * SB + s) * (G * P) + gp];
            const size_t base = ((size_t)(MP / 32) + 2 * s) * (G * P) + gp;
#pragma unroll
            for (int c = 0; c < 2; ++c) { hinr[base + (size_t)c * (G * P)] = hr; hini[base + (size_t)c * (G * P)] = hi;
                const float e0 = er[base + (size_t)c * (G * P)], e1 = ei[base + (size_t)c * (G * P)];
                const float nr = a32.x * hr - a32.y * hi + e0, ni = a32.x * hi + a32.y * hr + e1; hr = nr; hi = ni; }
            o_re_s[((size_t)l * SB + s) * (G * P) + gp] = hr; o_im_s[((size_t)l * SB + s) * (G * P) + gp] = hi;
        }
    }
}

__device__ __forceinline__ void phase_m3(const Frame& F, const Args& A, const int l) {
    s5_units<true>(F, A, l, F.lds + F.wave * (32 * TR_PITCH));
}

#define MIXER_M1(L) phase_m1<1>(F, a, L);
#define MIXER_M2(L) phase_m2(F, a, L, bid);
#define MIXER_M3(L) phase_m3(F, a, L);
#if defined(DEFER_L1)
constexpr int P0_DEFER = DEFER_L1;
constexpr int P0_EARLY_ITEMS = P0_ITEMS - 2 * P0_DEFER;
#else
constexpr int P0_EARLY_ITEMS = P0_ITEMS;
#endif
__device__ __forceinline__ void p0_convert(const Frame& F, const Args& A, LAS unsigned char* scr, const int lo, const int hi, const int w, const int nw) {
    int it = lo + w;
    if (it < hi) {
        P0Item cur = p0_decode(A, F.ws, it); f32x4 r0[8], r1[8]; p0_load(cur, r0, r1, F.lane);
        for (;;) {
            const int nx = it + nw; const bool more = nx < hi; P0Item nxt = cur; f32x4 n0[8], n1[8];
            if (more) { nxt = p0_decode(A, F.ws, nx); p0_load(nxt, n0, n1, F.lane); }
            p0_finish(cur, r0, r1, scr, F.lane);
            if (!more) break;
#pragma unroll
            for (int s = 0; s < 8; ++s) { r0[s] = n0[s]; r1[s] = n1[s]; }
            cur = nxt; it = nx;
        }
    }
}
__device__ __forceinline__ void phase_wmax(const Frame& F, const Args& A) {
    LAS float* red = (LAS float*)F.lds; const int nblk = F.NGW / 8, blk = F.gw / 8;
    constexpr int NCB = FF / 256, NT = 2 * DEPTH * 2 * NCB * 8;
    for (int t = blk; t < NT; t += nblk) {
        const int kc = t & 7, cb = (t >> 3) % NCB, mi = (t >> 3) / NCB, gu = mi & 1, f = (mi >> 1) & 1, l = mi >> 2;
        const float* W = A.in[f == 0 ? (gu == 0 ? 6 : 7) : (gu == 0 ? 27 : 28)] + ((size_t)l * D + kc * 128 + F.wave * 16) * FF + cb * 256 + 4 * F.lane;
        const float* gp = A.in[f == 0 ? 5 : 26] + l * D + kc * 128 + F.wave * 16;
        f32x4 v[16];
#pragma unroll
        for (int i = 0; i < 16; ++i) v[i] = *(const f32x4*)(W + (size_t)i * FF);
        f32x4 m = {0.f, 0.f, 0.f, 0.f};
#pragma unroll
        for (int i = 0; i < 16; ++i) { const float g = fabsf(gp[i]); m.x = fmaxf(m.x, fabsf(v[i].x) * g); m.y = fmaxf(m.y, fabsf(v[i].y) * g); m.z = fmaxf(m.z, fabsf(v[i].z) * g); m.w = fmaxf(m.w, fabsf(v[i].w) * g); }
        *(LAS f32x4*)(red + F.wave * 256 + 4 * F.lane) = m;
        __syncthreads();
        if (F.tid < 256) { float mx = 0.f;
#pragma unroll
            for (int w = 0; w < 8; ++w) mx = fmaxf(mx, red[w * 256 + F.tid]);
            __hip_atomic_fetch_max((unsigned*)(F.ws + WS_CMAX) + (l * 2 + f) * 2 * FF + gu * FF + cb * 256 + F.tid, __float_as_uint(mx), __ATOMIC_RELAXED, __HIP_MEMORY_SCOPE_AGENT); }
        __syncthreads();
    }
}
__device__ __forceinline__ void phase_p0(const Frame& F, const Args& A) {
    LAS unsigned char* scr = F.lds + F.wave * P0_SCR;
#define in A.in
    p0_convert(F, A, scr, 0, P0_EARLY_ITEMS, F.gw, F.NGW);
    for (int l = 0; l < DEPTH; ++l) {
        bf16* wl = (bf16*)(F.ws + WS_W + (size_t)l * W_LAYER);
        for (int i = F.gw * 64 + F.lane; i < 512 * 16; i += F.NGW * 64) { const int n = i >> 4, c = i & 15, gi = n >> 7;
            *(v4u*)(wl + W_POOL / 2 + (size_t)n * 256 + ((gi & 1) ^ 1) * 128 + c * 8) = (v4u){0u, 0u, 0u, 0u}; }
    }
    for (int m = F.gw; m < M; m += F.NGW) {
        const float* src = m < MP ? in[0] + (size_t)m * D : in[1] + (size_t)(m - MP) * D;
        init_row(F, src, (bf16*)(F.ws + WS_XB) + (size_t)m * D, (float*)(F.ws + WS_SSQ) + (size_t)m * 32, (unsigned*)(F.ws + WS_XQ + (size_t)m * D), (float*)(F.ws + WS_QSB) + m);
    }
    unsigned char* tab = F.ws + WS_TAB;
    for (int i = F.gw * 64 + F.lane; i < DEPTH * G * P; i += F.NGW * 64) {
        const int p = i % P, g = (i / P) % G, l = i / (P * G); const S5Coef c = s5_coef(A, l, g, p);
        ((f32x2*)(tab + TAB_A))[i] = (f32x2){c.ar, c.ai};
        float r = c.ar, im = c.ai;
#pragma unroll
        for (int s = 0; s < 5; ++s) { const float nr = r * r - im * im, ni = 2.0f * r * im; r = nr; im = ni; }
        ((f32x2*)(tab + TAB_A32))[i] = (f32x2){r, im};
    }
    for (int i = F.gw * 64 + F.lane; i < DEPTH * G * 4 * 64; i += F.NGW * 64) {
        const int ln = i & 63, j = (i >> 6) & 3, g = (i >> 8) % G, l = i / (256 * G);
        {
            const int c = ln & 31, hf = ln >> 5, p = 32 * (j & 1) + c; const S5Coef cf = s5_coef(A, l, g, p); float v[8];
#pragma unroll
            for (int e = 0; e < 8; ++e) { const int ch = 8 * hf + e; const float br = in[14][((size_t)(l * G + g) * P + p) * H + ch], bi = in[15][((size_t)(l * G + g) * P + p) * H + ch];
                v[e] = j < 2 ? cf.kr * br - cf.ki * bi : cf.kr * bi + cf.ki * br; }
            ((v4u*)(tab + TAB_BB))[i] = (v4u){pk2(v[0], v[1]), pk2(v[2], v[3]), pk2(v[4], v[5]), pk2(v[6], v[7])};
        }
        {
            const int ch = ln & 15, fq = ln >> 4; float v[8];
#pragma unroll
            for (int e = 0; e < 8; ++e) { const int k = 32 * j + 8 * fq + e, sg = k >> 2, comp = k & 3, p = sg + 32 * (comp >> 1);
                v[e] = (comp & 1) ? -in[17][((size_t)(l * G + g) * H + ch) * P + p] : in[16][((size_t)(l * G + g) * H + ch) * P + p]; }
            ((v4u*)(tab + TAB_C))[i] = (v4u){pk2(v[0], v[1]), pk2(v[2], v[3]), pk2(v[4], v[5]), pk2(v[6], v[7])};
        }
    }
}
#undef in
__device__ __forceinline__ void phase_fin(const Frame& F, const Args& A) {
    const float* gn = A.in[30];
    for (int m = F.gw; m < M; m += F.NGW) {
        const float* sp = (const float*)(F.ws + WS_SSQ) + (size_t)m * 32; float s = F.lane < 32 ? sp[F.lane] : 0.f; s = wave_sum(s, F.lane);
        const float r = __builtin_amdgcn_rsqf(s * (1.0f / D) + EPS);
        const v2u* xr = (const v2u*)((const bf16*)(F.ws + WS_XB) + (size_t)m * D) + F.lane; f32x4* yr = (f32x4*)(F.out + (size_t)m * D) + F.lane; const f32x4* gr = (const f32x4*)gn + F.lane;
#pragma unroll
        for (int j = 0; j < 4; ++j) { const v2u w = xr[64 * j]; const f32x4 gg = gr[64 * j];
            __builtin_nontemporal_store((f32x4){pg8::bf_lo(w.x) * r * gg.x, pg8::bf_hi(w.x) * r * gg.y, pg8::bf_lo(w.y) * r * gg.z, pg8::bf_hi(w.y) * r * gg.w}, yr + 64 * j); }
    }
}
#define PH_SETUP \
    const int tid_ = wid0 * 64 + pg8::fresh_lane(); const Args& a = kargs(); unsigned char* ws_ = a.ws; \
    Frame F; F.lds = (LAS unsigned char*)lds_raw; F.tid = tid_; F.lane = F.tid & 63; F.wave = wid0; \
    const int Gd = gridDim.x, bid = blockIdx.x; \
    { const int vcu = (Gd % 8 == 0) ? (bid % 8) * (Gd / 8) + bid / 8 : bid; F.gw = vcu * 8 + F.wave; F.NGW = Gd * 8; } \
    F.out = a.out; F.ws = ws_; (void)Gd; (void)bid;

template <int L, int K, bool DRY>
__device__ __forceinline__ void run_phase(unsigned char* lds_raw, const int wid0) {
    PH_SETUP
    constexpr size_t WL = WS_W + (size_t)(L < 0 ? 0 : L) * W_LAYER;
    if constexpr (K == 100) phase_p0(F, a);
    else if constexpr (K == 102) phase_wmax(F, a);
    else if constexpr (K == 101) phase_fin(F, a);
    else if constexpr (K == 0 || K == 8) {
        constexpr int KE = I8U_ON ? D / 2 : D;
        pg8::Gemm g{(bf16*)(ws_ + (I8U_ON ? WS_XQ : WS_XB)), (bf16*)(ws_ + WL + (K == 0 ? W_UP1 : W_UP2)), KE, KE, KE, 0, 0}; pg8::StaticOrder S; S.init(M, 2 * FF, KE, Gd, bid);
        if constexpr (K == 0) { pg8::EpiUp<0> E{L}; pg8::gemm_phase<false>(F.lds, F.tid, F.wave, g, S, E); } else { pg8::EpiUp<1> E{L}; pg8::gemm_phase<false>(F.lds, F.tid, F.wave, g, S, E); }
#if defined(DEFER_L1)
        if constexpr (L == 0 && !DRY) {
            constexpr int NT = (M / 256) * (2 * FF / 256); const int nlast = NT - (NT / Gd) * Gd, nidle = Gd - nlast;
            if (nlast > 0 && bid >= nlast) { const int lo = P0_EARLY_ITEMS + (K == 0 ? 0 : P0_DEFER), hi = lo + P0_DEFER;
                const int lane2 = pg8::fresh_lane(); Frame F2 = F; F2.lane = lane2; F2.tid = wid0 * 64 + lane2;
                p0_convert(F2, a, F.lds + F.wave * P0_SCR, lo, hi, (bid - nlast) * 8 + F.wave, nidle * 8); }
        }
#endif
    } else if constexpr (K == 1 || K == 9) {
        pg8::Gemm g{(bf16*)(ws_ + WS_H), (bf16*)(ws_ + WL + (K == 1 ? W_DN1 : W_DN2)), FF, FF, FF, 0, MP}; pg8::StaticOrder S; S.init(MP, D, FF, Gd, bid);
        if constexpr (I8U_ON && K == 9 && L + 1 < DEPTH) { pg8::EpiRes<false, 0, 2> E{DRY ? 0.f : 0.5f}; pg8::gemm_phase<true>(F.lds, F.tid, F.wave, g, S, E); }
        else { pg8::EpiRes<false, 0, 0> E{DRY ? 0.f : 0.5f}; pg8::gemm_phase<true>(F.lds, F.tid, F.wave, g, S, E); }
    } else if constexpr (K == 2) {
        pg8::Gemm g{(bf16*)(ws_ + WS_XB), (bf16*)(ws_ + WL + W_IN), D, D, D, 0, MP}; pg8::StaticOrder S; S.init(MP, D, D, Gd, bid);
        pg8::EpiIn E{}; pg8::gemm_phase<true>(F.lds, F.tid, F.wave, g, S, E);
    } else if constexpr (K == 3) { MIXER_M1(L) }
    else if constexpr (K == 4) { MIXER_M2(L) }
    else if constexpr (K == 5) { MIXER_M3(L) }
    else if constexpr (K == 6) {
        const int hg = Gd / 2;
        { pg8::Gemm g{(bf16*)(ws_ + WS_GB), (bf16*)(ws_ + WL + W_GLU), SW, SW, SW, 0, MP}; pg8::StaticOrder S; S.init(MP, SW, SW, hg, bid < hg ? bid : -1);
          pg8::EpiMix<0> E{L}; pg8::gemm_phase<true>(F.lds, F.tid, F.wave, g, S, E); }
        { pg8::Gemm g{(bf16*)(ws_ + WS_PRE), (bf16*)(ws_ + WL + W_POOL), 256, PW, 256, 256, MP}; pg8::StaticOrder S; S.init(MP, PW, 256, Gd - hg, bid >= hg ? bid - hg : -1);
          pg8::EpiMix<1> E{L}; pg8::gemm_phase<true>(F.lds, wid0 * 64 + pg8::fresh_lane(), F.wave, g, S, E); }
    } else if constexpr (K == 7) {
        pg8::Gemm g{(bf16*)(ws_ + WS_MC), (bf16*)(ws_ + WL + W_OUT), D, D, D, 0, MP}; pg8::StaticOrder S; S.init(MP, D, D, Gd, bid);
        constexpr int QX = I8U_ON ? 1 : 0; pg8::EpiRes<true, 8, QX> E{DRY ? 0.f : 1.f}; pg8::gemm_phase<true>(F.lds, F.tid, F.wave, g, S, E);
    }
}
#ifndef PROBE_DUP
#define PROBE_DUP -1
#endif
#define GRID_BAR() xcd_barrier_fn((unsigned*)(kargs().ws + WS_CTL), xb_xcc_id(), MISC + 8)
#if defined(XL_SEAMS)
#define SEAM_BAR(K) do { if (((K) == 1 || (K) == 2 || (K) == 5 || (K) == 6) && MISC[12] != 0u) xl_barrier_fn((unsigned*)(kargs().ws + WS_CTL), MISC + 8); else GRID_BAR(); } while (0)
#else
#define SEAM_BAR(K) GRID_BAR()
#endif
constexpr int PH_PER_LAYER = 10, PH_FIN = 1 + 2 * PH_PER_LAYER, PH_TOTAL = PH_FIN + 1;
#define PHASE(ph, L, K) if (ph_lo <= (ph) && (ph) < ph_hi) { \
    if (PROBE_DUP == (K)) { run_phase<L, K, true>(lds_raw, wid0); GRID_BAR(); } \
    run_phase<L, K, false>(lds_raw, wid0); if ((ph) + 1 < ph_hi) SEAM_BAR(K); }
#define LAYER(L) PHASE(1 + 10 * L + 0, L, 0) PHASE(1 + 10 * L + 1, L, 1) PHASE(1 + 10 * L + 2, L, 2) PHASE(1 + 10 * L + 3, L, 3) PHASE(1 + 10 * L + 4, L, 4) \
                 PHASE(1 + 10 * L + 5, L, 5) PHASE(1 + 10 * L + 6, L, 6) PHASE(1 + 10 * L + 7, L, 7) PHASE(1 + 10 * L + 8, L, 8) PHASE(1 + 10 * L + 9, L, 9)

__global__ void __launch_bounds__(512, 2) mega(Args a_) {
    extern __shared__ __attribute__((aligned(16))) unsigned char lds_raw[];
    volatile LAS unsigned* MISC = (volatile LAS unsigned*)((LAS unsigned char*)lds_raw + LDSCTL_OFF);
    if (threadIdx.x < 64) MISC[threadIdx.x] = 0u;
    __syncthreads();
    const int ph_lo = a_.ph_lo, ph_hi = a_.ph_hi; const int wid0 = __builtin_amdgcn_readfirstlane(threadIdx.x >> 6);
    if (ph_hi - ph_lo > 1 || PROBE_DUP >= 0) (void)xcd_barrier_post((unsigned*)(a_.ws + WS_CTL), MISC + 8);
    if (threadIdx.x == 0) __hip_atomic_store((unsigned*)(a_.ws + WS_CTL) + XL_TAB + blockIdx.x, xb_xcc_id(), __ATOMIC_RELAXED, __HIP_MEMORY_SCOPE_AGENT);
#if defined(I8U)
#if defined(PROBE_WMAX2)
    if (ph_lo == 0) { run_phase<-1, 102, false>(lds_raw, wid0); GRID_BAR(); }
#endif
    if (ph_lo == 0) { run_phase<-1, 102, false>(lds_raw, wid0); GRID_BAR(); }
#endif
    PHASE(0, -1, 100)
#if defined(XL_SEAMS)
    if (ph_lo == 0 && ph_hi > 1) xl_census((unsigned*)(kargs().ws + WS_CTL), MISC + 8);
#endif
#if defined(PROBE_NBAR)
    for (int i_ = 0; i_ < PROBE_NBAR; ++i_) GRID_BAR();
#endif
    LAYER(0)
    LAYER(1)
    PHASE(PH_FIN, -1, 101)
}
static void launch_mega(hipStream_t stream, const Args& base, int lo, int hi, int grid) {
    Args a = base; a.ph_lo = lo; a.ph_hi = hi;
#if !defined(PLAIN_LAUNCH)
    void* kargs_[] = {&a};
    hipError_t e = hipLaunchCooperativeKernel((const void*)mega, dim3(grid), dim3(512), kargs_, LDS_BYTES, stream);
    if (e != hipSuccess) fprintf(stderr, "kernel_launch: cooperative launch failed: %s (grid %d)\n", hipGetErrorString(e), grid);
#else
    hipLaunchKernelGGL(mega, dim3(grid), dim3(512), LDS_BYTES, stream, a);
#endif
}
extern "C" void kernel_launch(void* const* d_in, const int* in_sizes, int n_in, void* d_out, int out_size, void* d_ws, size_t ws_size, hipStream_t stream) {
    static int grid = 0;
    if (grid == 0) {
        if (n_in != 31 || ws_size < WS_END) { fprintf(stderr, "kernel_launch: unexpected n_in %d / ws_size %zu (need %zu)\n", n_in, ws_size, (size_t)WS_END); grid = -1; return; }
        int dev = 0, cus = 0, per_cu = 0;
        (void)hipGetDevice(&dev); (void)hipDeviceGetAttribute(&cus, hipDeviceAttributeMultiprocessorCount, dev);
        if (hipFuncSetAttribute((const void*)mega, hipFuncAttributeMaxDynamicSharedMemorySize, LDS_BYTES) != hipSuccess) { fprintf(stderr, "kernel_launch: hipFuncSetAttribute failed\n"); grid = -1; return; }
        if (hipOccupancyMaxActiveBlocksPerMultiprocessor(&per_cu, (const void*)mega, 512, LDS_BYTES) != hipSuccess || per_cu < 1) { fprintf(stderr, "kernel_launch: occupancy query says %d blocks/CU\n", per_cu); }
        (void)hipGetLastError();
        if (cus < 256 || per_cu < 1) { fprintf(stderr, "kernel_launch: built for a 256-CU device with >= 1 resident workgroup per CU (got %d CUs, %d per CU); nothing launched\n", cus, per_cu); grid = -1; return; }
        grid = 256;
    }
    if (grid < 0) return;
    (void)hipMemsetAsync((char*)d_ws + WS_CTL, 0, CTL_ZERO_BYTES, stream);
    Args a{}; for (int i = 0; i < 31; ++i) a.in[i] = (const float*)d_in[i];
    a.out = (float*)d_out; a.ws = (unsigned char*)d_ws;
#if defined(MK_PER_PHASE)
    for (int ph = 0; ph < PH_TOTAL; ++ph) launch_mega(stream, a, ph, ph + 1, grid);
#else
    launch_mega(stream, a, 0, PH_TOTAL, grid);
#endif
}
```

Measured before the change: 1.157 ms.

## Enable peeled GEMM first iteration, panel seams, fused weight prep and balanced phases

```diff
diff --git a/kernel.hip b/kernel.hip
--- a/kernel.hip
+++ b/kernel.hip
@@ -5,6 +5,17 @@
 #define DEFER_L1 600
 #define XL_SEAMS 1
 #define I8U 1
+#define PEEL_U 1
+#define XP_SEAMS 1
+#define WMAX_NT 1
+#define WMAX_PIPE 1
+#define H_WT 1
+#define P0_FUSE 1
+#define P0_W2 3
+#define M2_BALANCE 1
+#define SCAN_BALANCE 1
+#define OUT_TAB 1
+#define NO_TRAIL 1
 namespace pg8 {
 __device__ __forceinline__ int fresh_lane() { int l; asm volatile("v_mbcnt_lo_u32_b32 %0, -1, 0\n\tv_mbcnt_hi_u32_b32 %0, -1, %0" : "=v"(l)); return l; }
 __device__ __forceinline__ float shfl_xor_l(float v, int mask, int lane) { return __builtin_bit_cast(float, __builtin_amdgcn_ds_bpermute((lane ^ mask) << 2, __builtin_bit_cast(int, v))); }
@@ -66,6 +77,9 @@
 #define PG8_MMA(ai, bj, At, Bt) do { __builtin_amdgcn_s_setprio(1); _Pragma("unroll") for (int m = 0; m < 4; ++m) _Pragma("unroll") for (int n = 0; n < 2; ++n) _Pragma("unroll") for (int k = 0; k < 2; ++k) \
         { if constexpr (Epi::I8) acc[ai][bj][m][n] = __builtin_bit_cast(f32x4, __builtin_amdgcn_mfma_i32_16x16x64_i8(__builtin_bit_cast(i32x4, Bt[n][k]), __builtin_bit_cast(i32x4, At[m][k]), __builtin_bit_cast(i32x4, acc[ai][bj][m][n]), 0, 0, 0)); \
           else acc[ai][bj][m][n] = __builtin_amdgcn_mfma_f32_16x16x32_bf16(Bt[n][k], At[m][k], acc[ai][bj][m][n], 0, 0, 0); } __builtin_amdgcn_s_setprio(0); } while (0)
+#define PG8_MMA0(ai, bj, At, Bt) do { __builtin_amdgcn_s_setprio(1); _Pragma("unroll") for (int m = 0; m < 4; ++m) _Pragma("unroll") for (int n = 0; n < 2; ++n) _Pragma("unroll") for (int k = 0; k < 2; ++k) { const f32x4 c_ = (k == 0) ? (f32x4){0.f, 0.f, 0.f, 0.f} : acc[ai][bj][m][n]; \
+        { if constexpr (Epi::I8) acc[ai][bj][m][n] = __builtin_bit_cast(f32x4, __builtin_amdgcn_mfma_i32_16x16x64_i8(__builtin_bit_cast(i32x4, Bt[n][k]), __builtin_bit_cast(i32x4, At[m][k]), __builtin_bit_cast(i32x4, c_), 0, 0, 0)); \
+          else acc[ai][bj][m][n] = __builtin_amdgcn_mfma_f32_16x16x32_bf16(Bt[n][k], At[m][k], c_, 0, 0, 0); } } __builtin_amdgcn_s_setprio(0); } while (0)
 #define PG8_STAGEX(b, gbase) do { if (RIDER) { if (lane < 16) __builtin_amdgcn_global_load_lds((const unsigned*)((const char*)(gbase) + voffX), (PG8_LAS unsigned*)(lds + STAGE_BYTES + (b) * 2048 + wid * 256), 16, 0, 0); } } while (0)
 #define PG8_LDX(b) do { if (RIDER) { _Pragma("unroll") for (int k = 0; k < 2; ++k) Ax[k] = *(const PG8_LAS bf16x8*)(lds + STAGE_BYTES + (b) * 2048 + xoff + k * 1024); } } while (0)
 #define PG8_MMAX() do { if (RIDER) { __builtin_amdgcn_s_setprio(1); if (wr == 0) { _Pragma("unroll") for (int n = 0; n < 2; ++n) _Pragma("unroll") for (int k = 0; k < 2; ++k) accx[n] = __builtin_amdgcn_mfma_f32_16x16x32_bf16(B0[n][k], Ax[k], accx[n], 0, 0, 0); } \
@@ -78,6 +92,7 @@
     Unit cur = S.next(0), nxt; int ui = 0;
     if (cur.nt == 0) return;
     f32x4 acc[2][2][4][2];
+    if constexpr (!Epi::PEEL) {
 #pragma unroll
     for (int a = 0; a < 2; ++a)
 #pragma unroll
@@ -86,13 +101,15 @@
             for (int m = 0; m < 4; ++m)
 #pragma unroll
                 for (int n = 0; n < 2; ++n) acc[a][b][m][n] = (f32x4){0.f, 0.f, 0.f, 0.f};
+    }
     bf16x8 At[4][2], B0[2][2], B1[2][2], Ax[2]; f32x4 accx[2] = {{0.f, 0.f, 0.f, 0.f}, {0.f, 0.f, 0.f, 0.f}};
     const size_t xstep = (size_t)16 * g.lda * 2;
     const char* cA = (const char*)g.A + (size_t)cur.pm * tstepA + (size_t)cur.pn * pnoffA; const char* cB = (const char*)g.Bt + (size_t)cur.pn * tstepB;
     const char* cX = (const char*)g.A + (size_t)g.xrow0 * g.lda * 2 + (size_t)cur.pm * xstep + (size_t)cur.pn * pnoffA;
     PG8_STAGE(PG8_SB(0, 0), cB, voffB); PG8_STAGE(PG8_SB(0, 1), cB + hstepB, voffB); PG8_STAGEA(PG8_SA(0, 0), cA, voffA); PG8_STAGEX(0, cX); PG8_STAGEA(PG8_SA(0, 1), cA + hstepA, voffA);
     if constexpr (Epi::RS_NP != 0) {
-        for (int i = 0; i < 8; ++i) { const Unit uu = S.next(i); if (uu.nt == 0) break; E.table(rtab + i * RS_STRIDE, uu.pm * BM, RIDER ? g.xrow0 + 16 * uu.pm : -1, tid, uu.pn); }
+        if constexpr (Epi::TABLE_ALL) E.table_all(rtab, S, tid);
+        else for (int i = 0; i < 8; ++i) { const Unit uu = S.next(i); if (uu.nt == 0) break; E.table(rtab + i * RS_STRIDE, uu.pm * BM, RIDER ? g.xrow0 + 16 * uu.pm : -1, tid, uu.pn); }
     }
     if (wr == 1) PG8_BAR;
     PG8_WAIT_V(2); PG8_BAR;
@@ -103,25 +120,37 @@
         const char* nA = has_next ? (const char*)g.A + (size_t)nxt.pm * tstepA + (size_t)nxt.pn * pnoffA : cA; const char* nB = has_next ? (const char*)g.Bt + (size_t)nxt.pn * tstepB : cB;
         const char* nX = has_next ? (const char*)g.A + (size_t)g.xrow0 * g.lda * 2 + (size_t)nxt.pm * xstep + (size_t)nxt.pn * pnoffA : cX;
         const int nt = cur.nt;
-        for (int t = 0; t < nt; t += 2) {
-            const bool last = (t == nt - 2);
-            const char* a1 = cA + (size_t)(t + 1) * kstep;
-            const char* a2 = last ? nA : cA + (size_t)(t + 2) * kstep; const char* b2 = last ? nB : cB + (size_t)(t + 2) * kstep;
-            const char* a3 = a2 + kstep; const char* b3 = b2 + kstep;
-            const char* x2 = last ? nX : cX + (size_t)(t + 2) * kstep; const char* x3 = x2 + kstep;
-            if constexpr (Epi::MID != 0) { if (t == Epi::MID) { const int ln_ = fresh_lane(); E.mid(acc, accx, cur, wr, ln_ & 15, ln_ >> 4, ln_); } }
-            PG8_LDB(B0, 0, 0); PG8_LDB(B1, 0, 1); PG8_SCHED; PG8_LDA(At, 0, 0); PG8_LDX(0); PG8_STAGEA(PG8_SA(1, 1), a1 + hstepA, voffA);
-            PG8_WV(8, 9); PG8_WAIT_L(0); PG8_BAR; PG8_MMA(0, 0, At, B0); PG8_MMA(0, 1, At, B1); PG8_MMAX(); PG8_BAR; PG8_SCHED;
-            PG8_LDA(At, 0, 1); PG8_STAGE(PG8_SB(0, 0), b2, voffB); PG8_STAGE(PG8_SB(0, 1), b2 + hstepB, voffB); PG8_STAGEA(PG8_SA(0, 0), a2, voffA); PG8_STAGEX(0, x2);
-            PG8_WV(8, 9); PG8_WAIT_L(0); PG8_BAR; PG8_MMA(1, 0, At, B0); PG8_MMA(1, 1, At, B1); PG8_BAR; PG8_SCHED;
-            PG8_LDB(B0, 1, 0); PG8_LDB(B1, 1, 1); PG8_SCHED; PG8_LDA(At, 1, 0); PG8_LDX(1); PG8_STAGEA(PG8_SA(0, 1), a2 + hstepA, voffA);
-            PG8_WV(8, 9); PG8_WAIT_L(0); PG8_BAR; PG8_MMA(0, 0, At, B0); PG8_MMA(0, 1, At, B1); PG8_MMAX(); PG8_BAR; PG8_SCHED;
-            PG8_LDA(At, 1, 1); PG8_STAGE(PG8_SB(1, 0), b3, voffB); PG8_STAGE(PG8_SB(1, 1), b3 + hstepB, voffB); PG8_STAGEA(PG8_SA(1, 0), a3, voffA); PG8_STAGEX(1, x3);
-            PG8_WV(8, 9); PG8_WAIT_L(0); PG8_BAR; PG8_MMA(1, 0, At, B0); PG8_MMA(1, 1, At, B1); PG8_BAR; PG8_SCHED;
+#define PG8_MMA_1 PG8_MMA0
+#define PG8_MMA_0 PG8_MMA
+#if defined(NO_TRAIL)
+#define PG8_STAGE_T(bufoff, gbase, voff, aux) do { if (lane < tl) PG8_STAGE_(bufoff, gbase, voff, aux); } while (0)
+#define PG8_STAGEX_T(b, gbase) do { if (RIDER) { if (lane < (tl < 16 ? tl : 16)) __builtin_amdgcn_global_load_lds((const unsigned*)((const char*)(gbase) + voffX), (PG8_LAS unsigned*)(lds + STAGE_BYTES + (b) * 2048 + wid * 256), 16, 0, 0); } } while (0)
+#else
+#define PG8_STAGE_T(bufoff, gbase, voff, aux) PG8_STAGE_(bufoff, gbase, voff, aux)
+#define PG8_STAGEX_T(b, gbase) PG8_STAGEX(b, gbase)
+#endif
+#define PG8_ITER(FIRST) { \
+            const bool last = (t == nt - 2); const int tl = (last && !has_next) ? 1 : 64; (void)tl; \
+            const char* a1 = cA + (size_t)(t + 1) * kstep; \
+            const char* a2 = last ? nA : cA + (size_t)(t + 2) * kstep; const char* b2 = last ? nB : cB + (size_t)(t + 2) * kstep; \
+            const char* a3 = a2 + kstep; const char* b3 = b2 + kstep; \
+            const char* x2 = last ? nX : cX + (size_t)(t + 2) * kstep; const char* x3 = x2 + kstep; \
+            if constexpr (Epi::MID != 0) { if (t == Epi::MID) { const int ln_ = fresh_lane(); E.mid(acc, accx, cur, wr, ln_ & 15, ln_ >> 4, ln_, rtab + (ui & 7) * RS_STRIDE); } } \
+            PG8_LDB(B0, 0, 0); PG8_LDB(B1, 0, 1); PG8_SCHED; PG8_LDA(At, 0, 0); PG8_LDX(0); PG8_STAGEA(PG8_SA(1, 1), a1 + hstepA, voffA); \
+            PG8_WV(8, 9); PG8_WAIT_L(0); PG8_BAR; PG8_MMA_##FIRST(0, 0, At, B0); PG8_MMA_##FIRST(0, 1, At, B1); PG8_MMAX(); PG8_BAR; PG8_SCHED; \
+            PG8_LDA(At, 0, 1); PG8_STAGE_T(PG8_SB(0, 0), b2, voffB, 0); PG8_STAGE_T(PG8_SB(0, 1), b2 + hstepB, voffB, 0); PG8_STAGE_T(PG8_SA(0, 0), a2, voffA, Epi::A_AUX); PG8_STAGEX_T(0, x2); \
+            PG8_WV(8, 9); PG8_WAIT_L(0); PG8_BAR; PG8_MMA_##FIRST(1, 0, At, B0); PG8_MMA_##FIRST(1, 1, At, B1); PG8_BAR; PG8_SCHED; \
+            PG8_LDB(B0, 1, 0); PG8_LDB(B1, 1, 1); PG8_SCHED; PG8_LDA(At, 1, 0); PG8_LDX(1); PG8_STAGE_T(PG8_SA(0, 1), a2 + hstepA, voffA, Epi::A_AUX); \
+            PG8_WV(8, 9); PG8_WAIT_L(0); PG8_BAR; PG8_MMA(0, 0, At, B0); PG8_MMA(0, 1, At, B1); PG8_MMAX(); PG8_BAR; PG8_SCHED; \
+            PG8_LDA(At, 1, 1); PG8_STAGE_T(PG8_SB(1, 0), b3, voffB, 0); PG8_STAGE_T(PG8_SB(1, 1), b3 + hstepB, voffB, 0); PG8_STAGE_T(PG8_SA(1, 0), a3, voffA, Epi::A_AUX); PG8_STAGEX_T(1, x3); \
+            PG8_WV(8, 9); PG8_WAIT_L(0); PG8_BAR; PG8_MMA(1, 0, At, B0); PG8_MMA(1, 1, At, B1); PG8_BAR; PG8_SCHED; \
         }
+        if constexpr (Epi::PEEL) { { const int t = 0; PG8_ITER(1) } for (int t = 2; t < nt; t += 2) PG8_ITER(0) }
+        else { for (int t = 0; t < nt; t += 2) PG8_ITER(0) }
         if (wr == 0) PG8_BAR;
         { const int ln_ = fresh_lane(); E(acc, accx, cur, wr, wc, ln_ & 15, ln_ >> 4, ln_, rtab + (ui & 7) * RS_STRIDE); }
         if (!has_next) break;
+        if constexpr (!Epi::PEEL) {
 #pragma unroll
         for (int a = 0; a < 2; ++a)
 #pragma unroll
@@ -130,6 +159,7 @@
                 for (int m = 0; m < 4; ++m)
 #pragma unroll
                     for (int n = 0; n < 2; ++n) acc[a][b][m][n] = (f32x4){0.f, 0.f, 0.f, 0.f};
+        }
         accx[0] = (f32x4){0.f, 0.f, 0.f, 0.f}; accx[1] = (f32x4){0.f, 0.f, 0.f, 0.f};
         cur = nxt; cA = nA; cB = nB; cX = nX; ++ui;
         if (wr == 1) PG8_BAR;
@@ -144,6 +174,12 @@
 #undef PG8_LDA
 #undef PG8_LDB
 #undef PG8_MMA
+#undef PG8_MMA0
+#undef PG8_MMA_0
+#undef PG8_MMA_1
+#undef PG8_ITER
+#undef PG8_STAGE_T
+#undef PG8_STAGEX_T
 #undef PG8_STAGEX
 #undef PG8_LDX
 #undef PG8_MMAX
@@ -252,6 +288,22 @@
     }
 }
 template <int NP> __device__ __forceinline__ void rs_table(PG8_LAS float* rt, int row0, int xrow0, int tid) { rs_table_q<NP, 0, 0>(rt, row0, xrow0, tid, false); }
+#if defined(OUT_TAB)
+constexpr bool OUT_TAB_ON = true;
+#else
+constexpr bool OUT_TAB_ON = false;
+#endif
+__device__ __forceinline__ void out_table(PG8_LAS float* rt, int row0, int xrow0, int tid) {
+    const float* sa = (const float*)(kargs().ws + WS_SSQS); const float* sb = (const float*)(kargs().ws + WS_SSQP);
+    int row = -1, sq = 0, sp = 0;
+    if (tid < BM) { row = row0 + tid; sq = RS_ROWS + tid; sp = RS_STRIDE + 16 + tid; }
+    else if (xrow0 >= 0 && tid < BM + 16) { row = xrow0 + tid - BM; sq = RS_STRIDE + (tid - BM); sp = RS_STRIDE + 272 + (tid - BM); }
+    if (row >= 0) { const f32x4* pa = (const f32x4*)(sa + (size_t)row * 16); const f32x4* pb = (const f32x4*)(sb + (size_t)row * 16); float a = 0.f, b = 0.f;
+#pragma unroll
+        for (int j = 0; j < 4; ++j) { const f32x4 u = pa[j], v = pb[j]; a += (u[0] + u[1]) + (u[2] + u[3]); b += (v[0] + v[1]) + (v[2] + v[3]); }
+        const float ra = __builtin_amdgcn_rsqf(a * (1.0f / SW) + EPS), rb = __builtin_amdgcn_rsqf(b * (1.0f / PW) + EPS);
+        rt[sq] = ra / rb; rt[sp] = rb; }
+}
 template <int QX>
 __device__ __forceinline__ void qi_table(PG8_LAS float* rt, int row0, int xrow0, int tid) {
     const float* qs = (const float*)(kargs().ws + (QX == 1 ? WS_QSA : WS_QSB));
@@ -267,11 +319,41 @@
 template <int F>
 struct EpiUp {
     int l;
+    #if defined(PEEL_U)
+    static constexpr bool PEEL = true;
+#else
+    static constexpr bool PEEL = false;
+#endif
+#if defined(TABLE_ALL_U) && defined(I8U)
+    static constexpr bool TABLE_ALL = true;
+#else
+    static constexpr bool TABLE_ALL = false;
+#endif
     static constexpr bool PERM = true, I8 = I8U_ON; static constexpr int MID = 0, A_AUX = 0, RS_NP = 32;
     __device__ __forceinline__ void table(PG8_LAS float* rt, int row0, int xrow0, int tid, int pn) const {
         if constexpr (I8) { rs_table_q<32, (F == 0 ? 2 : 1), (F == 1 ? 2 : 0)>(rt, row0, xrow0, tid, l + 1 < DEPTH);
             if (tid < 256) rt[RS_ROWS + tid] = __uint_as_float(((const unsigned*)(kargs().ws + WS_CMAX))[(l * 2 + F) * 2 * FF + (tid >> 7) * FF + pn * HALF + (tid & 127)]); }
         else rs_table<32>(rt, row0, xrow0, tid); }
+    template <class Sched>
+    __device__ __forceinline__ void table_all(PG8_LAS float* rtab, const Sched& S, int tid) const {
+        unsigned char* ws = kargs().ws; const float* ssq = (const float*)(ws + WS_SSQ); const int half = __builtin_amdgcn_readfirstlane(tid >> 8), r = tid & 255;
+        const float* qin = (const float*)(ws + (F == 0 ? WS_QSB : WS_QSA)); float* qout = (float*)(ws + WS_QSB); const bool qout_on = F == 1 && l + 1 < DEPTH;
+        const unsigned* cmax = (const unsigned*)(ws + WS_CMAX) + (l * 2 + F) * 2 * FF + (r >> 7) * FF + (r & 127);
+        f32x4 p[4][8]; float qv[4]; unsigned cv[4]; int row[4]; bool ok[4];
+#pragma unroll
+        for (int j = 0; j < 4; ++j) { const Unit u = S.next(2 * j + half); ok[j] = u.nt != 0; row[j] = u.pm * BM + r; qv[j] = 0.f; cv[j] = 0u;
+            if (ok[j]) { const f32x4* sp = (const f32x4*)(ssq + (size_t)row[j] * 32);
+#pragma unroll
+                for (int e = 0; e < 8; ++e) p[j][e] = sp[e];
+                qv[j] = qin[row[j]]; cv[j] = cmax[u.pn * HALF]; } }
+#pragma unroll
+        for (int j = 0; j < 4; ++j) if (ok[j]) { float s = 0.f;
+#pragma unroll
+            for (int e = 0; e < 8; ++e) s += (p[j][e][0] + p[j][e][1]) + (p[j][e][2] + p[j][e][3]);
+            const float rv = __builtin_amdgcn_rsqf(s * (1.0f / D) + EPS); PG8_LAS float* rt = rtab + (2 * j + half) * RS_STRIDE;
+            rt[r] = rv * qv[j] * (1.0f / 127.0f); rt[RS_ROWS + r] = __uint_as_float(cv[j]);
+            if (qout_on) qout[row[j]] = (QCLIP / 127.0f) * __builtin_amdgcn_rcpf(rv); }
+    }
     static __device__ __forceinline__ float af(float v) { if constexpr (I8) return (float)__builtin_bit_cast(int, v); else return v; }
     __device__ __forceinline__ void operator()(const f32x4 (&acc)[2][2][4][2], const f32x4 (&accx)[2], const Unit& u, int wr, int wc, int fr, int fq, int lane, const PG8_LAS float* rt) const {
         unsigned char* ws = kargs().ws; bf16_t* Hout = (bf16_t*)(ws + WS_H);
@@ -299,16 +381,33 @@
                         const f32x2 dn = ex + 1.0f; f32x2 rc; rc.x = __builtin_amdgcn_rcpf(dn.x); rc.y = __builtin_amdgcn_rcpf(dn.y);
                         const f32x2 hv = ((gg * uu) * r2) * rc; const unsigned pk = cvt_pk_bf16(hv.x, hv.y);
                         if (n == 0 && hh == 0) w.x = pk; else if (n == 0) w.y = pk; else if (hh == 0) w.z = pk; else w.w = pk; }
+#if defined(H_WT)
+                { bf16_t* hp = Hout + (size_t)(row0 + ai * HALF + m * 16) * FF + col0; asm volatile("global_store_dwordx4 %0, %1, off sc0 sc1\n\ts_nop 1" :: "v"(hp), "v"(w) : "memory"); } }
+#else
                 *(u32x4*)(Hout + (size_t)(row0 + ai * HALF + m * 16) * FF + col0) = w; }
+#endif
     }
 };
 
-template <bool ROWALPHA, int MIDK, int QX>
+template <bool WT> __device__ __forceinline__ void st16(void* p, const u32x4 w) { if constexpr (WT) asm volatile("global_store_dwordx4 %0, %1, off sc0 sc1\n\ts_nop 1" :: "v"(p), "v"(w) : "memory"); else *(u32x4*)p = w; }
+template <bool WT> __device__ __forceinline__ void st8(void* p, const u32x2 w) { if constexpr (WT) asm volatile("global_store_dwordx2 %0, %1, off sc0 sc1\n\ts_nop 1" :: "v"(p), "v"(w) : "memory"); else *(u32x2*)p = w; }
+template <bool ROWALPHA, int MIDK, int QX, bool WT = false>
 struct EpiRes {
-    static constexpr bool PERM = true, I8 = false; static constexpr int MID = MIDK, A_AUX = A_AUX_RES, RS_NP = QX ? 32 : 0;
-    __device__ __forceinline__ void table(PG8_LAS float* rt, int row0, int xrow0, int tid, int) const { if constexpr (QX != 0) qi_table<QX>(rt, row0, xrow0, tid); }
+    static constexpr bool PERM = true, I8 = false, PEEL = false, TABLE_ALL = false; static constexpr int MID = MIDK, A_AUX = A_AUX_RES, RS_NP = QX ? 32 : 0;
+    __device__ __forceinline__ void table(PG8_LAS float* rt, int row0, int xrow0, int tid, int) const { if constexpr (QX != 0) qi_table<QX>(rt, row0, xrow0, tid); if constexpr (OUT_TAB_ON && ROWALPHA && MIDK != 0 && QX != 0) out_table(rt, row0, xrow0, tid); }
     float alpha;
-    __device__ __forceinline__ void mid(f32x4 (&acc)[2][2][4][2], f32x4 (&accx)[2], const Unit& u, int wr, int fr, int fq, int lane) const {
+    __device__ __forceinline__ void mid(f32x4 (&acc)[2][2][4][2], f32x4 (&accx)[2], const Unit& u, int wr, int fr, int fq, int lane, const PG8_LAS float* rt) const {
+        if constexpr (OUT_TAB_ON && ROWALPHA && QX != 0) {
+#pragma unroll
+            for (int ai = 0; ai < 2; ++ai)
+#pragma unroll
+                for (int m = 0; m < 4; ++m) { const float q = rt[RS_ROWS + ai * HALF + wr * 64 + m * 16 + fr];
+#pragma unroll
+                    for (int bj = 0; bj < 2; ++bj)
+#pragma unroll
+                        for (int n = 0; n < 2; ++n) acc[ai][bj][m][n] = acc[ai][bj][m][n] * q; }
+            const float qx = rt[RS_STRIDE + fr]; accx[0] = accx[0] * qx; accx[1] = accx[1] * qx; return;
+        }
         unsigned char* ws = kargs().ws; const float* ssqA = (const float*)(ws + WS_SSQS); const float* ssqB = (const float*)(ws + WS_SSQP);
         const int row0 = u.pm * BM + wr * 64 + fr;
         float ra[2][4], rb[2][4]; row_rstd<16>(ra, ssqA, row0, fq, 1.0f / SW, lane); row_rstd<16>(rb, ssqB, row0, fq, 1.0f / PW, lane);
@@ -327,7 +426,12 @@
         unsigned char* ws = kargs().ws; bf16_t* XB = (bf16_t*)(ws + WS_XB); float* ssq_out = (float*)(ws + WS_SSQ); const float* ssqB = (const float*)(ws + WS_SSQP);
         const int row0 = u.pm * BM + wr * 64 + fr, col0 = u.pn * BM + wc * 32 + 8 * fq;
         float al[2][4];
-        if (ROWALPHA) row_rstd<16>(al, ssqB, row0, fq, 1.0f / PW, lane);
+        if constexpr (OUT_TAB_ON && ROWALPHA && MIDK != 0 && QX != 0) {
+#pragma unroll
+            for (int ai = 0; ai < 2; ++ai)
+#pragma unroll
+                for (int m = 0; m < 4; ++m) al[ai][m] = rt[RS_STRIDE + 16 + ai * HALF + wr * 64 + m * 16 + fr];
+        } else if (ROWALPHA) row_rstd<16>(al, ssqB, row0, fq, 1.0f / PW, lane);
 #pragma unroll
         for (int ai = 0; ai < 2; ++ai)
 #pragma unroll
@@ -339,23 +443,24 @@
                     for (int n = 0; n < 2; ++n)
 #pragma unroll
                         for (int e = 0; e < 4; ++e) o[n * 4 + e] = xv[n * 4 + e] + acc[ai][bj][m][n][e] * a;
-                    *(u32x4*)(br + bj * HALF) = pack8(o);
+                    st16<WT>(br + bj * HALF, pack8(o));
                     if constexpr (QX != 0) { const float qi = rt[ai * HALF + wr * 64 + m * 16 + fr];
-                        *(u32x2*)(ws + WS_XQ + (size_t)row * D + col0 + bj * HALF) = (u32x2){q8_pack4(o[0] * qi, o[1] * qi, o[2] * qi, o[3] * qi), q8_pack4(o[4] * qi, o[5] * qi, o[6] * qi, o[7] * qi)}; }
+                        st8<WT>(ws + WS_XQ + (size_t)row * D + col0 + bj * HALF, (u32x2){q8_pack4(o[0] * qi, o[1] * qi, o[2] * qi, o[3] * qi), q8_pack4(o[4] * qi, o[5] * qi, o[6] * qi, o[7] * qi)}); }
 #pragma unroll
                     for (int e = 0; e < 8; ++e) s += o[e] * o[e]; }
                 put_ssq<32>(ssq_out, row, u.pn, wc, 0, false, s, fq, lane);
                 }
         {
-            const int row = MP + 16 * u.pm + fr; const float a = ROWALPHA ? row_rstd1<16>(ssqB, row, fq, 1.0f / PW, lane) * alpha : alpha;
+            const int row = MP + 16 * u.pm + fr; float a;
+            if constexpr (OUT_TAB_ON && ROWALPHA && MIDK != 0 && QX != 0) a = rt[RS_STRIDE + 272 + fr] * alpha; else a = ROWALPHA ? row_rstd1<16>(ssqB, row, fq, 1.0f / PW, lane) * alpha : alpha;
             bf16_t* br = XB + (size_t)row * D + col0 + wr * HALF; float xv[8], o[8]; unpack8(xv, *(const u32x4*)br);
 #pragma unroll
             for (int n = 0; n < 2; ++n)
 #pragma unroll
                 for (int e = 0; e < 4; ++e) o[n * 4 + e] = xv[n * 4 + e] + accx[n][e] * a;
-            *(u32x4*)br = pack8(o); float s = 0.f;
+            st16<WT>(br, pack8(o)); float s = 0.f;
             if constexpr (QX != 0) { const float qi = rt[BM + fr];
-                *(u32x2*)(ws + WS_XQ + (size_t)row * D + col0 + wr * HALF) = (u32x2){q8_pack4(o[0] * qi, o[1] * qi, o[2] * qi, o[3] * qi), q8_pack4(o[4] * qi, o[5] * qi, o[6] * qi, o[7] * qi)}; }
+                st8<WT>(ws + WS_XQ + (size_t)row * D + col0 + wr * HALF, (u32x2){q8_pack4(o[0] * qi, o[1] * qi, o[2] * qi, o[3] * qi), q8_pack4(o[4] * qi, o[5] * qi, o[6] * qi, o[7] * qi)}); }
 #pragma unroll
             for (int e = 0; e < 8; ++e) s += o[e] * o[e];
             put_ssq<32>(ssq_out, row, u.pn, wc, wr, true, s, fq, lane);
@@ -364,7 +469,7 @@
 };
 
 struct EpiIn {
-    static constexpr bool PERM = true, I8 = false; static constexpr int MID = 0, A_AUX = 0, RS_NP = 32;
+    static constexpr bool PERM = true, I8 = false, PEEL = false, TABLE_ALL = false; static constexpr int MID = 0, A_AUX = 0, RS_NP = 32;
     __device__ __forceinline__ void table(PG8_LAS float* rt, int row0, int xrow0, int tid, int) const { rs_table_q<32, 0, (I8U_ON ? 1 : 0)>(rt, row0, xrow0, tid, true); }
     __device__ __forceinline__ void operator()(const f32x4 (&acc)[2][2][4][2], const f32x4 (&accx)[2], const Unit& u, int wr, int wc, int fr, int fq, int lane, const PG8_LAS float* rt) const {
         unsigned char* ws = kargs().ws; bf16_t* U = (bf16_t*)(ws + WS_U);
@@ -396,7 +501,7 @@
 
 template <int MODE>
 struct EpiMix {
-    static constexpr bool PERM = true, I8 = false; static constexpr int MID = 0, A_AUX = 0, RS_NP = 0;
+    static constexpr bool PERM = true, I8 = false, PEEL = false, TABLE_ALL = false; static constexpr int MID = 0, A_AUX = 0, RS_NP = 0;
     __device__ __forceinline__ void table(PG8_LAS float*, int, int, int, int) const {}
     int l;
     __device__ __forceinline__ u32x4 one(const f32x4 a0, const f32x4 a1, const f32x4 v0, const f32x4 v1, const bf16_t* gp) const {
@@ -508,6 +613,19 @@
         const unsigned ep = st[5]; st[5] = ep + 1u; const unsigned nl = gridDim.x / 8u; unsigned* cnt = ctl + XL_CNT(blockIdx.x & 7u);
         xb_add(cnt, 1u);
         XB_SPIN(xb_ld(cnt) < (ep + 1u) * nl, ctl);
+        __builtin_amdgcn_fence(__ATOMIC_ACQUIRE, "agent");
+        asm volatile("s_waitcnt vmcnt(0)" ::: "memory");
+    }
+    __syncthreads();
+}
+#define XP_CNT(p) (9000 + 16 * (p))
+__device__ __attribute__((noinline)) void xp_barrier_fn(unsigned* ctl, int pm_arrive, int pm_wait, volatile LAS unsigned* st) {
+    asm volatile("s_waitcnt vmcnt(0)" ::: "memory");
+    __syncthreads();
+    if (threadIdx.x == 0) {
+        const unsigned ep = st[6]; st[6] = ep + 1u;
+        xb_add(ctl + XP_CNT(pm_arrive), 1u);
+        XB_SPIN(xb_ld(ctl + XP_CNT(pm_wait)) < (ep + 1u) * 4u, ctl);
         __builtin_amdgcn_fence(__ATOMIC_ACQUIRE, "agent");
         asm volatile("s_waitcnt vmcnt(0)" ::: "memory");
     }
@@ -560,7 +678,11 @@
 __device__ __forceinline__ void p0_load(const P0Item& I, f32x4 (&r0)[8], f32x4 (&r1)[8], int lane) {
     const int q = lane & 15, kp = lane >> 4;
 #pragma unroll
-    for (int s = 0; s < 8; ++s) { const float* wp = I.W + (size_t)(8 * s + 2 * kp) * I.N + 4 * q; r0[s] = __builtin_nontemporal_load((const f32x4*)wp); r1[s] = __builtin_nontemporal_load((const f32x4*)(wp + I.N)); }
+    for (int s = 0; s < 8; ++s) { const float* wp = I.W + (size_t)(8 * s + 2 * kp) * I.N + 4 * q;
+#if defined(P0_Q8_PLAIN)
+        if (I.cmax != nullptr) { r0[s] = *(const f32x4*)wp; r1[s] = *(const f32x4*)(wp + I.N); } else
+#endif
+        { r0[s] = __builtin_nontemporal_load((const f32x4*)wp); r1[s] = __builtin_nontemporal_load((const f32x4*)(wp + I.N)); } }
 }
 __device__ __forceinline__ void p0_finish(const P0Item& I, const f32x4 (&r0)[8], const f32x4 (&r1)[8], LAS unsigned char* scr, int lane) {
     const int q = lane & 15, kp = lane >> 4;
@@ -694,17 +816,24 @@
 __device__ __forceinline__ void s5_units(const Frame& F, const Args& A, const int l, LAS unsigned char* tr) {
     constexpr int NUL = 34 * G;
     const int x = blockIdx.x & 7, lw = (blockIdx.x >> 3) * 8 + F.wave, nlw = (gridDim.x >> 3) * 8;
-    int it = lw; if (it >= NUL) return;
+#if defined(SCAN_BALANCE)
+    const bool bal = nlw == 256;
+#define S5_UNIT_AT(r) (bal ? ((r) < 4 ? lw + (r) * 256 : (((r) == 4 && F.wave < 2) ? 1024 + (int)(blockIdx.x >> 3) * 2 + F.wave : NUL)) : lw + (r) * nlw)
+#else
+#define S5_UNIT_AT(r) (lw + (r) * nlw)
+#endif
+    int r = 0, it = S5_UNIT_AT(0); if (it >= NUL) return;
     S5Tab T; int gl = it % G; s5_load_tab<FINAL>(T, F, A, l, gl);
     S5In cur; s5_load_in<FINAL>(cur, F, s5_chunk_of(it, x) * 64, gl);
     for (;;) {
-        const int nx = it + nlw; S5In nxt = cur; const int gn = nx % G;
+        const int nx = S5_UNIT_AT(r + 1); S5In nxt = cur; const int gn = nx % G;
         if (nx < NUL) s5_load_in<FINAL>(nxt, F, s5_chunk_of(nx, x) * 64, gn);
         s5_unit<FINAL>(F, T, cur, s5_chunk_of(it, x) * 64, gl, tr);
         if (nx >= NUL) break;
         if (gn != gl) { s5_load_tab<FINAL>(T, F, A, l, gn); gl = gn; }
-        cur = nxt; it = nx;
-    }
+        cur = nxt; it = nx; ++r;
+    }
+#undef S5_UNIT_AT
 }
 
 template <int W>
@@ -741,10 +870,20 @@
     if (PART & 1) s5_units<false>(F, A, l, nullptr);
     if (!(PART & 2)) return;
     const float* hist = A.in[4] + (size_t)l * SB * HIST * PW;
+#if defined(M2_BALANCE)
+    { const int b = blockIdx.x, nh = gridDim.x / 2, nw2 = nh * 8, total = NSC * 4;
+      for (int r = 0; r < 3; ++r) { int it = -1;
+          if (b >= nh) { if (r < 2) it = r * nw2 + (b - nh) * 8 + F.wave; }
+          else if (F.wave == 0) it = 2 * nw2 + b + r * nh;
+          if (it < 0 || it >= total) continue;
+          const int sc = it >> 2, grp = it & 3;
+          if (grp == 0) pool_unit<2>(F, hist, sc, 0); else if (grp == 1) pool_unit<4>(F, hist, sc, 1); else if (grp == 2) pool_unit<8>(F, hist, sc, 2); else pool_unit<16>(F, hist, sc, 3); } }
+#else
     for (int it = F.gw; it < NSC * 4; it += F.NGW) {
         const int sc = it >> 2, grp = it & 3;
         if (grp == 0) pool_unit<2>(F, hist, sc, 0); else if (grp == 1) pool_unit<4>(F, hist, sc, 1); else if (grp == 2) pool_unit<8>(F, hist, sc, 2); else pool_unit<16>(F, hist, sc, 3);
     }
+#endif
     float* tail_p = F.out + (size_t)M * D + 2 * DEPTH * PB * G * P + (size_t)l * PB * HIST * PW;
     float* tail_s = F.out + (size_t)M * D + 2 * DEPTH * PB * G * P + DEPTH * PB * HIST * PW + 2 * DEPTH * SB * G * P + (size_t)l * SB * HIST * PW;
     for (int it = F.gw; it < (PB + SB) * HIST; it += F.NGW) {
@@ -814,13 +953,31 @@
 #else
 constexpr int P0_EARLY_ITEMS = P0_ITEMS;
 #endif
+__device__ __forceinline__ int p0_order(int pos) {
+#if defined(I8U) && defined(P0_Q8_FIRST)
+    static_assert(P0_ITEMS - P0_EARLY_ITEMS <= P0_PER_LAYER - 3520, "the deferred tail must lie inside the last layer's non-int8 tail");
+    constexpr int NQ = 4 * 704, NQ_ALL = DEPTH * NQ;
+    if (pos >= P0_EARLY_ITEMS) return pos;
+    if (pos < NQ_ALL) { const int l = pos / NQ, rr = pos % NQ; return l * P0_PER_LAYER + (rr < 1408 ? rr : rr + 704); }
+    int q = pos - NQ_ALL;
+    constexpr int NO = P0_PER_LAYER - NQ; const int l = q / NO; q %= NO;
+    return l * P0_PER_LAYER + (q < 704 ? 1408 + q : 3520 + (q - 704));
+#elif defined(I8U) && defined(P0_FUSE)
+    static_assert(P0_ITEMS - P0_EARLY_ITEMS <= P0_PER_LAYER - 3520, "the deferred tail must lie inside the last layer's non-int8 tail");
+    if (pos >= P0_EARLY_ITEMS) return pos;
+    constexpr int NO = P0_PER_LAYER - 4 * 704; const int l = pos / NO, q = pos % NO;
+    return l * P0_PER_LAYER + (q < 704 ? 1408 + q : 3520 + (q - 704));
+#else
+    return pos;
+#endif
+}
 __device__ __forceinline__ void p0_convert(const Frame& F, const Args& A, LAS unsigned char* scr, const int lo, const int hi, const int w, const int nw) {
     int it = lo + w;
     if (it < hi) {
-        P0Item cur = p0_decode(A, F.ws, it); f32x4 r0[8], r1[8]; p0_load(cur, r0, r1, F.lane);
+        P0Item cur = p0_decode(A, F.ws, p0_order(it)); f32x4 r0[8], r1[8]; p0_load(cur, r0, r1, F.lane);
         for (;;) {
             const int nx = it + nw; const bool more = nx < hi; P0Item nxt = cur; f32x4 n0[8], n1[8];
-            if (more) { nxt = p0_decode(A, F.ws, nx); p0_load(nxt, n0, n1, F.lane); }
+            if (more) { nxt = p0_decode(A, F.ws, p0_order(nx)); p0_load(nxt, n0, n1, F.lane); }
             p0_finish(cur, r0, r1, scr, F.lane);
             if (!more) break;
 #pragma unroll
@@ -829,37 +986,8 @@
         }
     }
 }
-__device__ __forceinline__ void phase_wmax(const Frame& F, const Args& A) {
-    LAS float* red = (LAS float*)F.lds; const int nblk = F.NGW / 8, blk = F.gw / 8;
-    constexpr int NCB = FF / 256, NT = 2 * DEPTH * 2 * NCB * 8;
-    for (int t = blk; t < NT; t += nblk) {
-        const int kc = t & 7, cb = (t >> 3) % NCB, mi = (t >> 3) / NCB, gu = mi & 1, f = (mi >> 1) & 1, l = mi >> 2;
-        const float* W = A.in[f == 0 ? (gu == 0 ? 6 : 7) : (gu == 0 ? 27 : 28)] + ((size_t)l * D + kc * 128 + F.wave * 16) * FF + cb * 256 + 4 * F.lane;
-        const float* gp = A.in[f == 0 ? 5 : 26] + l * D + kc * 128 + F.wave * 16;
-        f32x4 v[16];
-#pragma unroll
-        for (int i = 0; i < 16; ++i) v[i] = *(const f32x4*)(W + (size_t)i * FF);
-        f32x4 m = {0.f, 0.f, 0.f, 0.f};
-#pragma unroll
-        for (int i = 0; i < 16; ++i) { const float g = fabsf(gp[i]); m.x = fmaxf(m.x, fabsf(v[i].x) * g); m.y = fmaxf(m.y, fabsf(v[i].y) * g); m.z = fmaxf(m.z, fabsf(v[i].z) * g); m.w = fmaxf(m.w, fabsf(v[i].w) * g); }
-        *(LAS f32x4*)(red + F.wave * 256 + 4 * F.lane) = m;
-        __syncthreads();
-        if (F.tid < 256) { float mx = 0.f;
-#pragma unroll
-            for (int w = 0; w < 8; ++w) mx = fmaxf(mx, red[w * 256 + F.tid]);
-            __hip_atomic_fetch_max((unsigned*)(F.ws + WS_CMAX) + (l * 2 + f) * 2 * FF + gu * FF + cb * 256 + F.tid, __float_as_uint(mx), __ATOMIC_RELAXED, __HIP_MEMORY_SCOPE_AGENT); }
-        __syncthreads();
-    }
-}
-__device__ __forceinline__ void phase_p0(const Frame& F, const Args& A) {
-    LAS unsigned char* scr = F.lds + F.wave * P0_SCR;
+__device__ __forceinline__ void p0_xinit_tables(const Frame& F, const Args& A) {
 #define in A.in
-    p0_convert(F, A, scr, 0, P0_EARLY_ITEMS, F.gw, F.NGW);
-    for (int l = 0; l < DEPTH; ++l) {
-        bf16* wl = (bf16*)(F.ws + WS_W + (size_t)l * W_LAYER);
-        for (int i = F.gw * 64 + F.lane; i < 512 * 16; i += F.NGW * 64) { const int n = i >> 4, c = i & 15, gi = n >> 7;
-            *(v4u*)(wl + W_POOL / 2 + (size_t)n * 256 + ((gi & 1) ^ 1) * 128 + c * 8) = (v4u){0u, 0u, 0u, 0u}; }
-    }
     for (int m = F.gw; m < M; m += F.NGW) {
         const float* src = m < MP ? in[0] + (size_t)m * D : in[1] + (size_t)(m - MP) * D;
         init_row(F, src, (bf16*)(F.ws + WS_XB) + (size_t)m * D, (float*)(F.ws + WS_SSQ) + (size_t)m * 32, (unsigned*)(F.ws + WS_XQ + (size_t)m * D), (float*)(F.ws + WS_QSB) + m);
@@ -890,6 +1018,138 @@
             ((v4u*)(tab + TAB_C))[i] = (v4u){pk2(v[0], v[1]), pk2(v[2], v[3]), pk2(v[4], v[5]), pk2(v[6], v[7])};
         }
     }
+#undef in
+}
+__device__ __forceinline__ void phase_wmax(const Frame& F, const Args& A) {
+    LAS float* red = (LAS float*)F.lds; const int nblk = F.NGW / 8, blk = F.gw / 8;
+    constexpr int NCB = FF / 256, NT = 2 * DEPTH * 2 * NCB * 8;
+#if defined(WMAX_PIPE)
+    for (int t0 = blk; t0 < NT; t0 += 3 * nblk) {
+        f32x4 v[3][16]; f32x4 m[3];
+#pragma unroll
+        for (int j = 0; j < 3; ++j) { const int t = t0 + j * nblk; if (t < NT) {
+            const int kc = t & 7, cb = (t >> 3) % NCB, mi = (t >> 3) / NCB, gu = mi & 1, f = (mi >> 1) & 1, l = (DEPTH - 1) - (mi >> 2);
+            const float* W = A.in[f == 0 ? (gu == 0 ? 6 : 7) : (gu == 0 ? 27 : 28)] + ((size_t)l * D + kc * 128 + F.wave * 16) * FF + cb * 256 + 4 * F.lane;
+#pragma unroll
+            for (int i = 0; i < 16; ++i) v[j][i] = __builtin_nontemporal_load((const f32x4*)(W + (size_t)i * FF)); } }
+#pragma unroll
+        for (int j = 0; j < 3; ++j) { const int t = t0 + j * nblk; m[j] = (f32x4){0.f, 0.f, 0.f, 0.f}; if (t < NT) {
+            const int kc = t & 7, mi = (t >> 3) / NCB, f = (mi >> 1) & 1, l = (DEPTH - 1) - (mi >> 2);
+            const float* gp = A.in[f == 0 ? 5 : 26] + l * D + kc * 128 + F.wave * 16;
+#pragma unroll
+            for (int i = 0; i < 16; ++i) { const float g = fabsf(gp[i]); m[j].x = fmaxf(m[j].x, fabsf(v[j][i].x) * g); m[j].y = fmaxf(m[j].y, fabsf(v[j][i].y) * g); m[j].z = fmaxf(m[j].z, fabsf(v[j][i].z) * g); m[j].w = fmaxf(m[j].w, fabsf(v[j][i].w) * g); } }
+            *(LAS f32x4*)(red + (j * 8 + F.wave) * 256 + 4 * F.lane) = m[j]; }
+        __syncthreads();
+#pragma unroll
+        for (int j = 0; j < 3; ++j) { const int t = t0 + j * nblk; if (t < NT && F.tid < 256) {
+            const int cb = (t >> 3) % NCB, mi = (t >> 3) / NCB, gu = mi & 1, f = (mi >> 1) & 1, l = (DEPTH - 1) - (mi >> 2); float mx = 0.f;
+#pragma unroll
+            for (int w = 0; w < 8; ++w) mx = fmaxf(mx, red[(j * 8 + w) * 256 + F.tid]);
+            __hip_atomic_fetch_max((unsigned*)(F.ws + WS_CMAX) + (l * 2 + f) * 2 * FF + gu * FF + cb * 256 + F.tid, __float_as_uint(mx), __ATOMIC_RELAXED, __HIP_MEMORY_SCOPE_AGENT); } }
+        __syncthreads();
+    }
+#else
+    for (int t = blk; t < NT; t += nblk) {
+        const int kc = t & 7, cb = (t >> 3) % NCB, mi = (t >> 3) / NCB, gu = mi & 1, f = (mi >> 1) & 1, l = (DEPTH - 1) - (mi >> 2);
+        const float* W = A.in[f == 0 ? (gu == 0 ? 6 : 7) : (gu == 0 ? 27 : 28)] + ((size_t)l * D + kc * 128 + F.wave * 16) * FF + cb * 256 + 4 * F.lane;
+        const float* gp = A.in[f == 0 ? 5 : 26] + l * D + kc * 128 + F.wave * 16;
+        f32x4 v[16];
+#pragma unroll
+#if defined(WMAX_NT)
+        for (int i = 0; i < 16; ++i) v[i] = __builtin_nontemporal_load((const f32x4*)(W + (size_t)i * FF));
+#else
+        for (int i = 0; i < 16; ++i) v[i] = *(const f32x4*)(W + (size_t)i * FF);
+#endif
+        f32x4 m = {0.f, 0.f, 0.f, 0.f};
+#pragma unroll
+        for (int i = 0; i < 16; ++i) { const float g = fabsf(gp[i]); m.x = fmaxf(m.x, fabsf(v[i].x) * g); m.y = fmaxf(m.y, fabsf(v[i].y) * g); m.z = fmaxf(m.z, fabsf(v[i].z) * g); m.w = fmaxf(m.w, fabsf(v[i].w) * g); }
+        *(LAS f32x4*)(red + F.wave * 256 + 4 * F.lane) = m;
+        __syncthreads();
+        if (F.tid < 256) { float mx = 0.f;
+#pragma unroll
+            for (int w = 0; w < 8; ++w) mx = fmaxf(mx, red[w * 256 + F.tid]);
+            __hip_atomic_fetch_max((unsigned*)(F.ws + WS_CMAX) + (l * 2 + f) * 2 * FF + gu * FF + cb * 256 + F.tid, __float_as_uint(mx), __ATOMIC_RELAXED, __HIP_MEMORY_SCOPE_AGENT); }
+        __syncthreads();
+    }
+#endif
+}
+#if defined(I8U) && defined(P0_FUSE)
+constexpr int Q8_CMAX_OFF = 64 * 2048, Q8_TASKS = 2 * DEPTH * 2 * (FF / 64);
+__device__ __forceinline__ void p0_q8_tasks(const Frame& F, const Args& A) {
+    LAS unsigned char* img = F.lds; LAS unsigned* cml = (LAS unsigned*)(F.lds + Q8_CMAX_OFF);
+    const int nblk = F.NGW / 8, blk = F.gw / 8, q = F.lane & 15, kp = F.lane >> 4;
+    for (int t = blk; t < Q8_TASKS; t += nblk) {
+        const int mi = t / (FF / 64), cb = t % (FF / 64), gu = mi & 1, f = (mi >> 1) & 1, l = mi >> 2, n0 = cb * 64;
+        const float* Wm = A.in[f == 0 ? (gu == 0 ? 6 : 7) : (gu == 0 ? 27 : 28)] + (size_t)l * D * FF + n0 + 4 * q;
+        const float* gn = A.in[f == 0 ? 5 : 26] + l * D;
+        if (F.tid < 64) cml[F.tid] = 0u;
+        __syncthreads();
+        float mx[4] = {0.f, 0.f, 0.f, 0.f};
+#pragma unroll 1
+        for (int rr = 0; rr < 2; ++rr) {
+            const int kb = (rr * 8 + F.wave) * 64; f32x4 r0[8], r1[8];
+#pragma unroll
+            for (int s = 0; s < 8; ++s) { const float* wp = Wm + (size_t)(kb + 8 * s + 2 * kp) * FF; r0[s] = __builtin_nontemporal_load((const f32x4*)wp); r1[s] = __builtin_nontemporal_load((const f32x4*)(wp + FF)); }
+#pragma unroll
+            for (int s = 0; s < 8; ++s) { const int k = kb + 8 * s + 2 * kp; const float g0 = gn[k], g1 = gn[k + 1];
+                const int dw = (k >> 1), ch = dw >> 2;
+#pragma unroll
+                for (int j = 0; j < 4; ++j) { const float a = r0[s][j] * g0, b = r1[s][j] * g1; mx[j] = fmaxf(mx[j], fmaxf(fabsf(a), fabsf(b)));
+                    *(LAS unsigned*)(img + (4 * q + j) * 2048 + (((ch ^ (q & 7)) << 2) | (dw & 3)) * 4) = pg8::cvt_pk_bf16(a, b); } }
+        }
+#pragma unroll
+        for (int j = 0; j < 4; ++j) { mx[j] = fmaxf(mx[j], pg8::shfl_xor_l(mx[j], 16, F.lane)); mx[j] = fmaxf(mx[j], pg8::shfl_xor_l(mx[j], 32, F.lane)); }
+        if (kp == 0) {
+#pragma unroll
+            for (int j = 0; j < 4; ++j) __hip_atomic_fetch_max(cml + 4 * q + j, __float_as_uint(mx[j]), __ATOMIC_RELAXED, __HIP_MEMORY_SCOPE_WORKGROUP); }
+        __syncthreads();
+        if (F.tid < 64) ((unsigned*)(F.ws + WS_CMAX))[(l * 2 + f) * 2 * FF + gu * FF + n0 + F.tid] = cml[F.tid];
+        unsigned char* wq = F.ws + WS_W + (size_t)l * W_LAYER + (f == 0 ? W_UP1 : W_UP2);
+#pragma unroll
+        for (int i = 0; i < 8; ++i) { const int pp = F.tid + 512 * i, n = pp >> 6, c = pp & 63, sw = (n >> 2) & 7;
+            const float qi = 127.0f / fmaxf(__uint_as_float(cml[n]), 1e-30f);
+            const v4u a = *(const LAS v4u*)(img + n * 2048 + (((2 * c) ^ sw) << 4)), b = *(const LAS v4u*)(img + n * 2048 + (((2 * c + 1) ^ sw) << 4));
+            v4u o;
+            o.x = pg8::q8_pack4(pg8::bf_lo(a.x) * qi, pg8::bf_hi(a.x) * qi, pg8::bf_lo(a.y) * qi, pg8::bf_hi(a.y) * qi); o.y = pg8::q8_pack4(pg8::bf_lo(a.z) * qi, pg8::bf_hi(a.z) * qi, pg8::bf_lo(a.w) * qi, pg8::bf_hi(a.w) * qi);
+            o.z = pg8::q8_pack4(pg8::bf_lo(b.x) * qi, pg8::bf_hi(b.x) * qi, pg8::bf_lo(b.y) * qi, pg8::bf_hi(b.y) * qi); o.w = pg8::q8_pack4(pg8::bf_lo(b.z) * qi, pg8::bf_hi(b.z) * qi, pg8::bf_lo(b.w) * qi, pg8::bf_hi(b.w) * qi);
+            const int dr = ((n0 + n) >> 7) * 256 + ((n0 + n) & 127) + (gu ? 128 : 0);
+            *(v4u*)(wq + (size_t)dr * D + 16 * c) = o; }
+        __syncthreads();
+    }
+}
+#endif
+#ifndef P0_W2
+#define P0_W2 5
+#endif
+#if defined(I8U) && defined(P0_FUSE)
+__device__ __forceinline__ void phase_p0_rest(const Frame& F, const Args& A, LAS unsigned char* scr);
+#endif
+__device__ __forceinline__ void phase_p0(const Frame& F, const Args& A) {
+    LAS unsigned char* scr = F.lds + F.wave * P0_SCR;
+#define in A.in
+#if defined(I8U) && defined(P0_FUSE)
+    p0_q8_tasks(F, A);
+    { const int nblk = F.NGW / 8, blk = F.gw / 8, n2 = Q8_TASKS > nblk ? Q8_TASKS - nblk : 0;
+      constexpr int W2 = P0_W2;
+      const bool two = blk < n2; if (two && F.wave >= W2) return;
+      const int lane2 = pg8::fresh_lane(); Frame G_ = F; G_.lane = lane2; G_.tid = F.wave * 64 + lane2;
+      G_.gw = two ? blk * W2 + F.wave : n2 * W2 + (blk - n2) * 8 + F.wave; G_.NGW = n2 * W2 + (nblk - n2) * 8;
+      phase_p0_rest(G_, A, scr); }
+    return;
+}
+__device__ __forceinline__ void phase_p0_rest(const Frame& F, const Args& A, LAS unsigned char* scr) {
+    p0_convert(F, A, scr, 0, P0_EARLY_ITEMS - DEPTH * 4 * 704, F.gw, F.NGW);
+#else
+    p0_convert(F, A, scr, 0, P0_EARLY_ITEMS, F.gw, F.NGW);
+#endif
+    for (int l = 0; l < DEPTH; ++l) {
+        bf16* wl = (bf16*)(F.ws + WS_W + (size_t)l * W_LAYER);
+        for (int i = F.gw * 64 + F.lane; i < 512 * 16; i += F.NGW * 64) { const int n = i >> 4, c = i & 15, gi = n >> 7;
+            *(v4u*)(wl + W_POOL / 2 + (size_t)n * 256 + ((gi & 1) ^ 1) * 128 + c * 8) = (v4u){0u, 0u, 0u, 0u}; }
+    }
+#if !defined(I8U) || !defined(P0_XINIT_EARLY)
+    p0_xinit_tables(F, A);
+#endif
 }
 #undef in
 __device__ __forceinline__ void phase_fin(const Frame& F, const Args& A) {
@@ -899,7 +1159,11 @@
         const float r = __builtin_amdgcn_rsqf(s * (1.0f / D) + EPS);
         const v2u* xr = (const v2u*)((const bf16*)(F.ws + WS_XB) + (size_t)m * D) + F.lane; f32x4* yr = (f32x4*)(F.out + (size_t)m * D) + F.lane; const f32x4* gr = (const f32x4*)gn + F.lane;
 #pragma unroll
+#if defined(FIN_NT)
+        for (int j = 0; j < 4; ++j) { const v2u w = __builtin_nontemporal_load(xr + 64 * j); const f32x4 gg = gr[64 * j];
+#else
         for (int j = 0; j < 4; ++j) { const v2u w = xr[64 * j]; const f32x4 gg = gr[64 * j];
+#endif
             __builtin_nontemporal_store((f32x4){pg8::bf_lo(w.x) * r * gg.x, pg8::bf_hi(w.x) * r * gg.y, pg8::bf_lo(w.y) * r * gg.z, pg8::bf_hi(w.y) * r * gg.w}, yr + 64 * j); }
     }
 }
@@ -915,7 +1179,11 @@
     PH_SETUP
     constexpr size_t WL = WS_W + (size_t)(L < 0 ? 0 : L) * W_LAYER;
     if constexpr (K == 100) phase_p0(F, a);
-    else if constexpr (K == 102) phase_wmax(F, a);
+    else if constexpr (K == 102) { phase_wmax(F, a);
+#if defined(P0_XINIT_EARLY)
+        p0_xinit_tables(F, a);
+#endif
+    }
     else if constexpr (K == 101) phase_fin(F, a);
     else if constexpr (K == 0 || K == 8) {
         constexpr int KE = I8U_ON ? D / 2 : D;
@@ -931,7 +1199,13 @@
 #endif
     } else if constexpr (K == 1 || K == 9) {
         pg8::Gemm g{(bf16*)(ws_ + WS_H), (bf16*)(ws_ + WL + (K == 1 ? W_DN1 : W_DN2)), FF, FF, FF, 0, MP}; pg8::StaticOrder S; S.init(MP, D, FF, Gd, bid);
-        if constexpr (I8U_ON && K == 9 && L + 1 < DEPTH) { pg8::EpiRes<false, 0, 2> E{DRY ? 0.f : 0.5f}; pg8::gemm_phase<true>(F.lds, F.tid, F.wave, g, S, E); }
+#if defined(RES_WT)
+        constexpr bool WTD = true;
+#else
+        constexpr bool WTD = false;
+#endif
+        if constexpr (I8U_ON && K == 9 && L + 1 < DEPTH) { pg8::EpiRes<false, 0, 2, WTD> E{DRY ? 0.f : 0.5f}; pg8::gemm_phase<true>(F.lds, F.tid, F.wave, g, S, E); }
+        else if constexpr (K == 9) { pg8::EpiRes<false, 0, 0, WTD> E{DRY ? 0.f : 0.5f}; pg8::gemm_phase<true>(F.lds, F.tid, F.wave, g, S, E); }
         else { pg8::EpiRes<false, 0, 0> E{DRY ? 0.f : 0.5f}; pg8::gemm_phase<true>(F.lds, F.tid, F.wave, g, S, E); }
     } else if constexpr (K == 2) {
         pg8::Gemm g{(bf16*)(ws_ + WS_XB), (bf16*)(ws_ + WL + W_IN), D, D, D, 0, MP}; pg8::StaticOrder S; S.init(MP, D, D, Gd, bid);
@@ -947,7 +1221,11 @@
           pg8::EpiMix<1> E{L}; pg8::gemm_phase<true>(F.lds, wid0 * 64 + pg8::fresh_lane(), F.wave, g, S, E); }
     } else if constexpr (K == 7) {
         pg8::Gemm g{(bf16*)(ws_ + WS_MC), (bf16*)(ws_ + WL + W_OUT), D, D, D, 0, MP}; pg8::StaticOrder S; S.init(MP, D, D, Gd, bid);
+#if defined(RES_WT)
+        constexpr int QX = I8U_ON ? 1 : 0; pg8::EpiRes<true, 8, QX, true> E{DRY ? 0.f : 1.f}; pg8::gemm_phase<true>(F.lds, F.tid, F.wave, g, S, E);
+#else
         constexpr int QX = I8U_ON ? 1 : 0; pg8::EpiRes<true, 8, QX> E{DRY ? 0.f : 1.f}; pg8::gemm_phase<true>(F.lds, F.tid, F.wave, g, S, E);
+#endif
     }
 }
 #ifndef PROBE_DUP
@@ -955,7 +1233,14 @@
 #endif
 #define GRID_BAR() xcd_barrier_fn((unsigned*)(kargs().ws + WS_CTL), xb_xcc_id(), MISC + 8)
 #if defined(XL_SEAMS)
+__device__ __forceinline__ int own_panel_n1024() { pg8::StaticOrder S; S.init(MP, D, D, gridDim.x, blockIdx.x); return S.next(0).pm; }
+__device__ __forceinline__ int own_panel_gp() { const int hg = gridDim.x / 2, b = blockIdx.x; pg8::StaticOrder S; if (b < hg) S.init(MP, SW, SW, hg, b); else S.init(MP, PW, 256, (int)gridDim.x - hg, b - hg); return S.next(0).pm; }
+#if defined(XP_SEAMS)
+#define SEAM_BAR(K) do { if (((K) == 1 || (K) == 6) && MISC[12] != 0u && gridDim.x == 256u) xp_barrier_fn((unsigned*)(kargs().ws + WS_CTL), (K) == 1 ? own_panel_n1024() : own_panel_gp(), own_panel_n1024(), MISC + 8); \
+    else if (((K) == 2 || (K) == 5) && MISC[12] != 0u) xl_barrier_fn((unsigned*)(kargs().ws + WS_CTL), MISC + 8); else GRID_BAR(); } while (0)
+#else
 #define SEAM_BAR(K) do { if (((K) == 1 || (K) == 2 || (K) == 5 || (K) == 6) && MISC[12] != 0u) xl_barrier_fn((unsigned*)(kargs().ws + WS_CTL), MISC + 8); else GRID_BAR(); } while (0)
+#endif
 #else
 #define SEAM_BAR(K) GRID_BAR()
 #endif
@@ -978,7 +1263,9 @@
 #if defined(PROBE_WMAX2)
     if (ph_lo == 0) { run_phase<-1, 102, false>(lds_raw, wid0); GRID_BAR(); }
 #endif
+#if !defined(P0_FUSE)
     if (ph_lo == 0) { run_phase<-1, 102, false>(lds_raw, wid0); GRID_BAR(); }
+#endif
 #endif
     PHASE(0, -1, 100)
 #if defined(XL_SEAMS)
```

Result: faster. 1.095 ms, median of 2 (-5.4%).
